# Kernel tuning notes

Measured on AMD Instinct MI355X. Metric: run time of the kernel, lower is better.

The kernel has to match this reference:

```python
"""Hybrid decoder trunk: DEPTH layers with Hymba-style parallel head groups.

Each layer (pre-RMSNorm, plain residual adds):
  h = h + 0.5 * SwiGLU_1(RMSNorm(h))                        # macaron half-step FFN (before mixing)
  n = RMSNorm(h); p = n @ W_in                              # ONE combined input projection
  columns of p -> [stick-breaking q,k,v | sliding-window GQA q,k,v]
  o_sb  = StickBreakingAttention(q_sb, k_sb, v_sb)          # 8 heads, strictly causal, no PE
  o_swa = SlidingWindowSinkGQA(q_sw, k_sw, v_sw) + T5 bias  # 8 q heads / 2 kv heads, window 128
  h = h + concat(RMSNorm(o_sb), RMSNorm(o_swa)) @ W_out     # ONE output projection
  h = h + 0.5 * SwiGLU_2(RMSNorm(h))                        # macaron half-step FFN (after mixing)
Final RMSNorm.

Inputs: x (BATCH, SEQ, D_MODEL) float32 plus parameters (see setup_inputs).
Output: (BATCH, SEQ, D_MODEL).
"""
import math
import jax, jax.numpy as jnp
from jax import lax

D_MODEL = 1024
BATCH = 8
SEQ = 2048
DEPTH = 2

HEAD_DIM = 64
SB_HEADS = 8
SWA_Q_HEADS = 8
SWA_KV_HEADS = 2
SWA_GROUP = SWA_Q_HEADS // SWA_KV_HEADS
WINDOW = 128
BLOCK = 128
N_BUCKETS = 32
MAX_DISTANCE = 128
D_FF = 2816
EPS = 1e-6
NEG_INF = -1e30

SB_WIDTH = SB_HEADS * HEAD_DIM
SWA_WIDTH = SWA_Q_HEADS * HEAD_DIM
KV_WIDTH = SWA_KV_HEADS * HEAD_DIM
MIX_WIDTH = SB_WIDTH + SWA_WIDTH
IN_WIDTH = 3 * SB_WIDTH + SWA_WIDTH + 2 * KV_WIDTH
SPLITS = (SB_WIDTH, 2 * SB_WIDTH, 3 * SB_WIDTH,
          3 * SB_WIDTH + SWA_WIDTH, 3 * SB_WIDTH + SWA_WIDTH + KV_WIDTH)


def rms_norm(x, g):
    xf = x.astype(jnp.float32)
    y = xf * lax.rsqrt(jnp.mean(xf * xf, axis=-1, keepdims=True) + EPS)
    return (y * g.astype(jnp.float32)).astype(x.dtype)


def swiglu(x, w_gu, w_down):
    gate, up = jnp.split(x @ w_gu, 2, axis=-1)
    return (jax.nn.silu(gate) * up) @ w_down


def t5_causal_bucket(dist):
    """T5 unidirectional bucket for non-negative distance t - s (int32)."""
    max_exact = N_BUCKETS // 2
    d = jnp.maximum(dist, 1).astype(jnp.float32)
    large = max_exact + (jnp.log(d / max_exact) / math.log(MAX_DISTANCE / max_exact)
                         * (N_BUCKETS - max_exact)).astype(jnp.int32)
    large = jnp.minimum(large, N_BUCKETS - 1)
    return jnp.where(dist < max_exact, dist, large)


def stick_breaking_attention(q, k, v):
    """q,k,v: (B,S,H,D) -> (B,S,H*D).
    A[t,s] = sigmoid(z_ts) * prod_{s<j<t} (1 - sigmoid(z_tj)), s < t only."""
    B, S = q.shape[:2]
    nblk = S // BLOCK
    outs = []
    for i in range(nblk):
        L = (i + 1) * BLOCK
        qi = q[:, i * BLOCK:L]
        z = jnp.einsum('bqhd,bkhd->bhqk', qi, k[:, :L],
                       preferred_element_type=jnp.float32) * (HEAD_DIM ** -0.5)
        t_pos = i * BLOCK + jnp.arange(BLOCK)[:, None]
        s_pos = jnp.arange(L)[None, :]
        causal = s_pos < t_pos
        neg_log_keep = jnp.where(causal, jax.nn.softplus(z), 0.0)
        suffix = lax.cumsum(neg_log_keep, axis=3, reverse=True) - neg_log_keep
        log_w = jax.nn.log_sigmoid(z) - suffix
        w = jnp.where(causal, jnp.exp(log_w), 0.0).astype(v.dtype)
        outs.append(jnp.einsum('bhqk,bkhd->bqhd', w, v[:, :L]))
    return jnp.concatenate(outs, axis=1).reshape(B, S, SB_WIDTH)


def sliding_window_sink_attention(q, k, v, sinks, rel_bias):
    """q: (B,S,Hq,D); k,v: (B,S,Hkv,D); sinks: (Hq,); rel_bias: (N_BUCKETS,Hq).
    Banded blocks: each 128-query block reads its own and the previous key block."""
    B, S = q.shape[:2]
    nblk = S // BLOCK
    qb = q.reshape(B, nblk, BLOCK, SWA_KV_HEADS, SWA_GROUP, HEAD_DIM)

    def band(t):
        tp = jnp.pad(t, ((0, 0), (BLOCK, 0), (0, 0), (0, 0)))
        prev = tp[:, :S].reshape(B, nblk, BLOCK, SWA_KV_HEADS, HEAD_DIM)
        cur = t.reshape(B, nblk, BLOCK, SWA_KV_HEADS, HEAD_DIM)
        return jnp.concatenate([prev, cur], axis=2)

    kb, vb = band(k), band(v)
    scores = jnp.einsum('bnqhgd,bnkhd->bnhgqk', qb, kb,
                        preferred_element_type=jnp.float32) * (HEAD_DIM ** -0.5)
    a = jnp.arange(BLOCK)[:, None]
    c = jnp.arange(2 * BLOCK)[None, :]
    dist = BLOCK + a - c
    bias = rel_bias.astype(jnp.float32)[t5_causal_bucket(jnp.maximum(dist, 0))]
    bias = bias.transpose(2, 0, 1).reshape(SWA_KV_HEADS, SWA_GROUP, BLOCK, 2 * BLOCK)
    in_band = (dist >= 0) & (dist < WINDOW)
    key_exists = (jnp.arange(nblk)[:, None] > 0) | (c >= BLOCK)
    mask = in_band[None] & key_exists[:, None, :]
    scores = jnp.where(mask[None, :, None, None], scores + bias, NEG_INF)
    sink = sinks.astype(jnp.float32).reshape(SWA_KV_HEADS, SWA_GROUP)[None, None, :, :, None, None]
    m = jnp.maximum(jnp.max(scores, axis=-1, keepdims=True), sink)
    p = jnp.exp(scores - m)
    p = (p / (jnp.sum(p, axis=-1, keepdims=True) + jnp.exp(sink - m))).astype(v.dtype)
    out = jnp.einsum('bnhgqk,bnkhd->bnqhgd', p, vb)
    return out.reshape(B, S, SWA_WIDTH)


def setup_inputs(seed: int = 0) -> dict:
    key = jax.random.key(seed)
    ks = jax.random.split(key, 16)
    f32 = jnp.float32

    def w(k, shape, fan_in):
        return jax.random.normal(k, shape, f32) * (fan_in ** -0.5)

    def gain(k, shape):
        return 1.0 + 0.02 * jax.random.normal(k, shape, f32)

    return {
        "x": jax.random.normal(ks[0], (BATCH, SEQ, D_MODEL), f32),
        "norm_ffn1": gain(ks[1], (DEPTH, D_MODEL)),
        "w_ffn1_gu": w(ks[2], (DEPTH, D_MODEL, 2 * D_FF), D_MODEL),
        "w_ffn1_down": w(ks[3], (DEPTH, D_FF, D_MODEL), D_FF),
        "norm_mix": gain(ks[4], (DEPTH, D_MODEL)),
        "w_in": w(ks[5], (DEPTH, D_MODEL, IN_WIDTH), D_MODEL),
        "sinks": 0.5 * jax.random.normal(ks[6], (DEPTH, SWA_Q_HEADS), f32),
        "norm_out_sb": gain(ks[7], (DEPTH, SB_WIDTH)),
        "norm_out_swa": gain(ks[8], (DEPTH, SWA_WIDTH)),
        "w_out": w(ks[9], (DEPTH, MIX_WIDTH, D_MODEL), MIX_WIDTH),
        "norm_ffn2": gain(ks[10], (DEPTH, D_MODEL)),
        "w_ffn2_gu": w(ks[11], (DEPTH, D_MODEL, 2 * D_FF), D_MODEL),
        "w_ffn2_down": w(ks[12], (DEPTH, D_FF, D_MODEL), D_FF),
        "rel_bias": 0.5 * jax.random.normal(ks[13], (N_BUCKETS, SWA_Q_HEADS), f32),
        "norm_final": gain(ks[14], (D_MODEL,)),
    }


def reference(x, norm_ffn1, w_ffn1_gu, w_ffn1_down, norm_mix, w_in, sinks,
              norm_out_sb, norm_out_swa, w_out, norm_ffn2, w_ffn2_gu, w_ffn2_down,
              rel_bias, norm_final):
    B, S, _ = x.shape
    h = x
    for l in range(DEPTH):
        h = h + 0.5 * swiglu(rms_norm(h, norm_ffn1[l]), w_ffn1_gu[l], w_ffn1_down[l])
        n = rms_norm(h, norm_mix[l])
        proj = n @ w_in[l]
        q_sb, k_sb, v_sb, q_sw, k_sw, v_sw = jnp.split(proj, SPLITS, axis=-1)
        o_sb = stick_breaking_attention(
            q_sb.reshape(B, S, SB_HEADS, HEAD_DIM),
            k_sb.reshape(B, S, SB_HEADS, HEAD_DIM),
            v_sb.reshape(B, S, SB_HEADS, HEAD_DIM))
        o_sw = sliding_window_sink_attention(
            q_sw.reshape(B, S, SWA_Q_HEADS, HEAD_DIM),
            k_sw.reshape(B, S, SWA_KV_HEADS, HEAD_DIM),
            v_sw.reshape(B, S, SWA_KV_HEADS, HEAD_DIM),
            sinks[l], rel_bias)
        mixed = jnp.concatenate([rms_norm(o_sb, norm_out_sb[l]),
                                 rms_norm(o_sw, norm_out_swa[l])], axis=-1)
        h = h + mixed @ w_out[l]
        h = h + 0.5 * swiglu(rms_norm(h, norm_ffn2[l]), w_ffn2_gu[l], w_ffn2_down[l])
    return rms_norm(h, norm_final)
```

## Files before the change

kernel.hip:

```cpp
#include <hip/hip_runtime.h>
#include <cstdio>
#include <cstdint>

namespace pg8 {
#define PG8_LAS __attribute__((address_space(3)))
typedef unsigned short bf16_t;
typedef short bf16x8 __attribute__((ext_vector_type(8)));
typedef float f32x4 __attribute__((ext_vector_type(4)));
typedef unsigned u32x4 __attribute__((ext_vector_type(4)));
constexpr int BM = 256, BK = 64, HALF = 128, HTB = HALF * BK * 2  , STAGE_BYTES = 8 * HTB, NXCD = 8, WGM = 8;

__host__ __device__ __forceinline__ int lds_byte(int r, int c) { const int st = (r >> 4) * 2 + (c >> 5), rr = r & 15, cc = c & 31, ob = rr * 64 + cc * 2; return st * 1024 + (ob ^ (((ob >> 9) & 1) << 5)); }
__host__ __device__ __forceinline__ void stage_rc(int b, int& R, int& C) { const int st = b / 1024, sb = b % 1024, swz = sb ^ (((sb >> 9) & 1) << 5); R = (st >> 1) * 16 + swz / 64; C = (st & 1) * 32 + (swz % 64) / 2; }
__host__ __device__ __forceinline__ int perm32(int rho) { const int n = rho >> 4, i = rho & 15; return 8 * (i >> 2) + 4 * n + (i & 3); }

struct Unit { int pm, pn; };
struct Gemm { const bf16_t* A; const bf16_t* Bt; int M, N, K; };

struct StaticOrder {
    int nM, nN, nwg, G, c;
    __host__ __device__ void init(int M, int N, int G_, int c_) { nM = M / BM; nN = N / BM; nwg = nM * nN; G = G_; c = c_; }
    __host__ __device__ bool next(int i, Unit& u) const {
        const long L = (long)i * G + c; if (L >= nwg) return false;
        int wgid = (int)L; { const int q = nwg / NXCD, r = nwg % NXCD, xcd = wgid % NXCD, off = wgid / NXCD; wgid = (xcd < r ? xcd * (q + 1) : r * (q + 1) + (xcd - r) * q) + off; }
        const int nig = WGM * nN, gid = wgid / nig, fm = gid * WGM, gsz = (nM - fm) < WGM ? (nM - fm) : WGM;
        u.pm = fm + ((wgid % nig) % gsz); u.pn = (wgid % nig) / gsz; return true;
    }
    __device__ __forceinline__ void a_ready(const Unit&) const {}
    __device__ __forceinline__ void done(const Unit&) const {}
};

__device__ __forceinline__ unsigned cvt_pk_bf16(float lo, float hi) { unsigned r; asm volatile("v_cvt_pk_bf16_f32 %0, %1, %2" : "=v"(r) : "v"(lo), "v"(hi)); return r; }
constexpr float RMS_EPS = 1e-6f;
__device__ __forceinline__ float row_rstd(const float* ssp, int row, float inv_n) { const f32x4 p = *(const f32x4*)(ssp + 4 * (size_t)row); return __builtin_amdgcn_rsqf(((p[0] + p[1]) + (p[2] + p[3])) * inv_n + RMS_EPS); }
__device__ __forceinline__ float silu_mul(float g, float u) { const float e = __builtin_amdgcn_exp2f(g * -1.4426950408889634f); return g * __builtin_amdgcn_rcpf(1.0f + e) * u; }

struct EpiSwiGLU {
    static constexpr bool PERM = true, AFTER_DRAIN = false;
    bf16_t* O; int ldc; const float* ssp;
    __device__ __forceinline__ void operator()(const f32x4 (&acc)[2][2][4][2], const Unit& u, int wr, int wc, int fr, int fq) const {
        const int row0 = u.pm * BM + wr * 64 + fr, col0 = u.pn * HALF + wc * 32 + 8 * fq;
#pragma unroll
        for (int ai = 0; ai < 2; ++ai)
#pragma unroll
            for (int m = 0; m < 4; ++m) { const int row = row0 + ai * HALF + m * 16; const float rs = row_rstd(ssp, row, 1.0f / 1024.0f);
                const f32x4 g0 = acc[ai][0][m][0] * rs, g1 = acc[ai][0][m][1] * rs, u0 = acc[ai][1][m][0] * rs, u1 = acc[ai][1][m][1] * rs;
                u32x4 w; w.x = cvt_pk_bf16(silu_mul(g0[0], u0[0]), silu_mul(g0[1], u0[1])); w.y = cvt_pk_bf16(silu_mul(g0[2], u0[2]), silu_mul(g0[3], u0[3]));
                w.z = cvt_pk_bf16(silu_mul(g1[0], u1[0]), silu_mul(g1[1], u1[1])); w.w = cvt_pk_bf16(silu_mul(g1[2], u1[2]), silu_mul(g1[3], u1[3]));
                *(u32x4*)(O + (size_t)row * ldc + col0) = w; }
    }
};
struct EpiProj {
    static constexpr bool PERM = true, AFTER_DRAIN = false;
    bf16_t* O; int ldc; const float* ssp; unsigned qmask; float qscale;
    __device__ __forceinline__ void operator()(const f32x4 (&acc)[2][2][4][2], const Unit& u, int wr, int wc, int fr, int fq) const {
        const int row0 = u.pm * BM + wr * 64 + fr, col0 = u.pn * BM + wc * 32 + 8 * fq;
        const float sc = ((qmask >> u.pn) & 1u) ? qscale : 1.0f;
#pragma unroll
        for (int ai = 0; ai < 2; ++ai)
#pragma unroll
            for (int m = 0; m < 4; ++m) { const int row = row0 + ai * HALF + m * 16; const float rs = row_rstd(ssp, row, 1.0f / 1024.0f) * sc;
#pragma unroll
                for (int bj = 0; bj < 2; ++bj) { const f32x4 v0 = acc[ai][bj][m][0] * rs, v1 = acc[ai][bj][m][1] * rs;
                    u32x4 w; w.x = cvt_pk_bf16(v0[0], v0[1]); w.y = cvt_pk_bf16(v0[2], v0[3]); w.z = cvt_pk_bf16(v1[0], v1[1]); w.w = cvt_pk_bf16(v1[2], v1[3]);
                    *(u32x4*)(O + (size_t)row * ldc + col0 + bj * HALF) = w; } }
    }
};
template <bool F32OUT> struct EpiRes {
    static constexpr bool PERM = true, AFTER_DRAIN = true;
    float* out; bf16_t* hb; float* ssp; float alpha;
    __device__ __forceinline__ void fused(f32x4 (&acc)[2][2][4][2], const Unit& u, int wr, int wc, int fr, int fq, PG8_LAS unsigned char* lds, int wid, int lane) const {
        PG8_LAS float* P = (PG8_LAS float*)lds;
        const int col0 = u.pn * BM + wc * 32 + 8 * fq;
#pragma unroll
        for (int ai = 0; ai < 2; ++ai)
#pragma unroll
            for (int m = 0; m < 4; ++m) { const int rl = ai * HALF + wr * 64 + m * 16 + fr; const size_t off = (size_t)(u.pm * BM + rl) * 1024 + col0; float s = 0.f;
#pragma unroll
                for (int bj = 0; bj < 2; ++bj) { const u32x4 b = *(const u32x4*)(hb + off + bj * HALF);
                    f32x4 v0, v1;
                    v0[0] = __uint_as_float(b.x << 16); v0[1] = __uint_as_float(b.x & 0xffff0000u); v0[2] = __uint_as_float(b.y << 16); v0[3] = __uint_as_float(b.y & 0xffff0000u);
                    v1[0] = __uint_as_float(b.z << 16); v1[1] = __uint_as_float(b.z & 0xffff0000u); v1[2] = __uint_as_float(b.w << 16); v1[3] = __uint_as_float(b.w & 0xffff0000u);
                    v0 = v0 + acc[ai][bj][m][0] * alpha; v1 = v1 + acc[ai][bj][m][1] * alpha;
                    if (F32OUT) { *(f32x4*)(out + off + bj * HALF) = v0; *(f32x4*)(out + off + bj * HALF + 4) = v1; }
                    else { u32x4 w; w.x = cvt_pk_bf16(v0[0], v0[1]); w.y = cvt_pk_bf16(v0[2], v0[3]); w.z = cvt_pk_bf16(v1[0], v1[1]); w.w = cvt_pk_bf16(v1[2], v1[3]);
                        *(u32x4*)(hb + off + bj * HALF) = w; }
                    s += (v0[0] * v0[0] + v0[1] * v0[1]) + (v0[2] * v0[2] + v0[3] * v0[3]) + (v1[0] * v1[0] + v1[1] * v1[1]) + (v1[2] * v1[2] + v1[3] * v1[3]); }
                s += __shfl_xor(s, 16); s += __shfl_xor(s, 32);
                if (fq == 0) P[rl * 4 + wc] = s; }
        asm volatile("s_waitcnt lgkmcnt(0)" ::: "memory"); __builtin_amdgcn_s_barrier(); asm volatile("" ::: "memory");
        const int t = wid * 64 + lane;
        if (t < 256) { const f32x4 p = *(const PG8_LAS f32x4*)(P + t * 4); ssp[(size_t)(u.pm * BM + t) * 4 + u.pn] = (p[0] + p[1]) + (p[2] + p[3]); }
        asm volatile("s_waitcnt lgkmcnt(0)" ::: "memory"); __builtin_amdgcn_s_barrier(); asm volatile("" ::: "memory");
    }
};

template <class Epi, class Sched, bool ALIGN_EPI = false, bool SP2 = false>
__device__ __forceinline__ void gemm_phase(PG8_LAS unsigned char* lds, const Gemm g, const Sched& S, const Epi& E) {
    int tid_ = threadIdx.x; asm volatile("" : "+v"(tid_));
    const int tid = tid_, wid = __builtin_amdgcn_readfirstlane(tid >> 6), lane = tid & 63, wr = wid >> 2, wc = wid & 3, fr = lane & 15, fq = lane >> 4;
    const int K = g.K, nt = K / BK;
    unsigned voffA[2], voffB[2];
#pragma unroll
    for (int i = 0; i < 2; ++i) { int R, C; stage_rc(tid * 16 + i * 8192, R, C); const int Rb = Epi::PERM ? ((R & ~31) + perm32(R & 31)) : R;
        voffA[i] = (unsigned)(R * K + C) * 2u; voffB[i] = (unsigned)(Rb * K + C) * 2u; }
    const size_t kstep = (size_t)(BK * 2);
    const size_t hstep = (size_t)HALF * K * 2;
    const size_t tstep = 2 * hstep;
    const unsigned ldsw = (unsigned)wid * 1024u;
    const int aoff = lds_byte(wr * 64 + fr, fq * 8), boff = lds_byte(wc * 32 + fr, fq * 8);
#define PG8_SA(b, h) (((b) * 2 + (h)) * HTB)
#define PG8_SB(b, h) ((4 + (b) * 2 + (h)) * HTB)
#define PG8_STAGE(bufoff, gbase, voff) do { _Pragma("unroll") for (int _i = 0; _i < 2; ++_i) \
        __builtin_amdgcn_global_load_lds((const unsigned*)((const char*)(gbase) + (voff)[_i]), (PG8_LAS unsigned*)(lds + (bufoff) + ldsw + _i * 8192), 16, 0, 0); } while (0)
#define PG8_LDA(dst, b, h) do { _Pragma("unroll") for (int m = 0; m < 4; ++m) _Pragma("unroll") for (int k = 0; k < 2; ++k) dst[m][k] = *(const PG8_LAS bf16x8*)(lds + PG8_SA(b, h) + aoff + m * 2048 + k * 1024); } while (0)
#define PG8_LDB(dst, b, h) do { _Pragma("unroll") for (int n = 0; n < 2; ++n) _Pragma("unroll") for (int k = 0; k < 2; ++k) dst[n][k] = *(const PG8_LAS bf16x8*)(lds + PG8_SB(b, h) + boff + n * 2048 + k * 1024); } while (0)
#define PG8_MMA(ai, bj, At, Bt) do { __builtin_amdgcn_s_setprio(1); _Pragma("unroll") for (int m = 0; m < 4; ++m) _Pragma("unroll") for (int n = 0; n < 2; ++n) _Pragma("unroll") for (int k = 0; k < 2; ++k) \
        acc[ai][bj][m][n] = __builtin_amdgcn_mfma_f32_16x16x32_bf16(Bt[n][k], At[m][k], acc[ai][bj][m][n], 0, 0, 0); __builtin_amdgcn_s_setprio(0); } while (0)
#define PG8_WAIT_V(n) asm volatile("s_waitcnt vmcnt(" #n ")" ::: "memory")
#define PG8_WAIT_L(n) asm volatile("s_waitcnt lgkmcnt(" #n ")" ::: "memory")
#define PG8_BAR __builtin_amdgcn_s_barrier()
#define PG8_SCHED __builtin_amdgcn_sched_barrier(0)
    Unit cur, nxt; int ui = 0;
    if (!S.next(0, cur)) return;
    f32x4 acc[2][2][4][2];
#pragma unroll
    for (int a = 0; a < 2; ++a)
#pragma unroll
        for (int b = 0; b < 2; ++b)
#pragma unroll
            for (int m = 0; m < 4; ++m)
#pragma unroll
                for (int n = 0; n < 2; ++n) acc[a][b][m][n] = (f32x4){0.f, 0.f, 0.f, 0.f};
    bf16x8 At[4][2], B0[2][2], B1[2][2];
    const char* cA = (const char*)g.A + (size_t)cur.pm * tstep; const char* cB = (const char*)g.Bt + (size_t)cur.pn * tstep;
    S.a_ready(cur);
    if constexpr (SP2) {
        PG8_STAGE(PG8_SB(0, 0), cB, voffB); PG8_STAGE(PG8_SB(0, 1), cB + hstep, voffB); PG8_STAGE(PG8_SA(0, 0), cA, voffA); PG8_STAGE(PG8_SA(0, 1), cA + hstep, voffA);
        if (wr == 1) PG8_BAR;
        PG8_WAIT_V(2); PG8_BAR;
        PG8_STAGE(PG8_SB(1, 0), cB + kstep, voffB); PG8_STAGE(PG8_SA(1, 0), cA + kstep, voffA); PG8_STAGE(PG8_SB(1, 1), cB + hstep + kstep, voffB);
        PG8_WAIT_V(6); PG8_BAR;
    } else {
        PG8_STAGE(PG8_SB(0, 0), cB, voffB); PG8_STAGE(PG8_SA(0, 0), cA, voffA); PG8_STAGE(PG8_SB(0, 1), cB + hstep, voffB); PG8_STAGE(PG8_SA(0, 1), cA + hstep, voffA);
        if (wr == 1) PG8_BAR;
        PG8_WAIT_V(4); PG8_BAR;
        PG8_STAGE(PG8_SB(1, 0), cB + kstep, voffB); PG8_STAGE(PG8_SA(1, 0), cA + kstep, voffA); PG8_STAGE(PG8_SB(1, 1), cB + hstep + kstep, voffB);
        PG8_WAIT_V(6); PG8_BAR;
    }
    for (;;) {
        const bool has_next = S.next(ui + 1, nxt);
        const char* nA = has_next ? (const char*)g.A + (size_t)nxt.pm * tstep : cA; const char* nB = has_next ? (const char*)g.Bt + (size_t)nxt.pn * tstep : cB;
        for (int t = 0; t < nt; t += 2) {
            const bool last = (t == nt - 2);
            const char* a1 = cA + (size_t)(t + 1) * kstep;
            const char* a2 = last ? nA : cA + (size_t)(t + 2) * kstep; const char* b2 = last ? nB : cB + (size_t)(t + 2) * kstep;
            const char* a3 = a2 + kstep; const char* b3 = b2 + kstep;
            if (last && has_next) S.a_ready(nxt);
            if constexpr (SP2) {
            PG8_LDB(B0, 0, 0); PG8_LDB(B1, 0, 1); PG8_SCHED; PG8_LDA(At, 0, 0); PG8_STAGE(PG8_SA(1, 1), a1 + hstep, voffA);
            PG8_WAIT_V(8); PG8_WAIT_L(0); PG8_BAR; PG8_MMA(0, 0, At, B0); PG8_MMA(0, 1, At, B1); PG8_BAR; PG8_SCHED;
            PG8_LDA(At, 0, 1); PG8_STAGE(PG8_SB(0, 0), b2, voffB); PG8_STAGE(PG8_SB(0, 1), b2 + hstep, voffB); PG8_STAGE(PG8_SA(0, 0), a2, voffA);
            PG8_WAIT_V(8); PG8_WAIT_L(0); PG8_BAR; PG8_MMA(1, 0, At, B0); PG8_MMA(1, 1, At, B1); PG8_BAR; PG8_SCHED;
            PG8_LDB(B0, 1, 0); PG8_LDB(B1, 1, 1); PG8_SCHED; PG8_LDA(At, 1, 0); PG8_STAGE(PG8_SA(0, 1), a2 + hstep, voffA);
            PG8_WAIT_V(8); PG8_WAIT_L(0); PG8_BAR; PG8_MMA(0, 0, At, B0); PG8_MMA(0, 1, At, B1); PG8_BAR; PG8_SCHED;
            PG8_LDA(At, 1, 1); PG8_STAGE(PG8_SB(1, 0), b3, voffB); PG8_STAGE(PG8_SB(1, 1), b3 + hstep, voffB); PG8_STAGE(PG8_SA(1, 0), a3, voffA);
            PG8_WAIT_V(8); PG8_WAIT_L(0); PG8_BAR; PG8_MMA(1, 0, At, B0); PG8_MMA(1, 1, At, B1); PG8_BAR; PG8_SCHED;
            } else {
            PG8_LDB(B0, 0, 0); PG8_SCHED; PG8_LDA(At, 0, 0); PG8_STAGE(PG8_SA(1, 1), a1 + hstep, voffA);
            PG8_WAIT_L(8); PG8_BAR; PG8_WAIT_L(0); PG8_MMA(0, 0, At, B0); PG8_BAR; PG8_SCHED;
            PG8_LDB(B1, 0, 1); PG8_STAGE(PG8_SB(0, 0), b2, voffB);
            PG8_BAR; PG8_WAIT_L(0); PG8_MMA(0, 1, At, B1); PG8_BAR;
            PG8_LDA(At, 0, 1); PG8_STAGE(PG8_SA(0, 0), a2, voffA);
            PG8_BAR; PG8_WAIT_L(0); PG8_MMA(1, 0, At, B0); PG8_BAR; PG8_SCHED;
            PG8_STAGE(PG8_SB(0, 1), b2 + hstep, voffB);
            PG8_WAIT_V(6); PG8_BAR; PG8_MMA(1, 1, At, B1); PG8_BAR;
            PG8_LDB(B0, 1, 0); PG8_SCHED; PG8_LDA(At, 1, 0); PG8_STAGE(PG8_SA(0, 1), a2 + hstep, voffA);
            PG8_WAIT_L(8); PG8_BAR; PG8_WAIT_L(0); PG8_MMA(0, 0, At, B0); PG8_BAR; PG8_SCHED;
            PG8_LDB(B1, 1, 1); PG8_STAGE(PG8_SB(1, 0), b3, voffB);
            PG8_BAR; PG8_WAIT_L(0); PG8_MMA(0, 1, At, B1); PG8_BAR;
            PG8_LDA(At, 1, 1); PG8_STAGE(PG8_SA(1, 0), a3, voffA);
            PG8_BAR; PG8_WAIT_L(0); PG8_MMA(1, 0, At, B0); PG8_BAR; PG8_SCHED;
            PG8_STAGE(PG8_SB(1, 1), b3 + hstep, voffB);
            PG8_WAIT_V(6); PG8_BAR; PG8_MMA(1, 1, At, B1); PG8_BAR;
            }
        }
        if constexpr (ALIGN_EPI) { if (wr == 0) PG8_BAR; }
        if constexpr (!Epi::AFTER_DRAIN) { E(acc, cur, wr, wc, fr, fq); S.done(cur); }
        if (!has_next) break;
#pragma unroll
        for (int a = 0; a < 2; ++a)
#pragma unroll
            for (int b = 0; b < 2; ++b)
#pragma unroll
                for (int m = 0; m < 4; ++m)
#pragma unroll
                    for (int n = 0; n < 2; ++n) acc[a][b][m][n] = (f32x4){0.f, 0.f, 0.f, 0.f};
        cur = nxt; cA = nA; cB = nB; ++ui;
        if constexpr (ALIGN_EPI) { if (wr == 1) PG8_BAR; }
    }
    PG8_WAIT_V(0);
    if constexpr (!ALIGN_EPI) { if (wr == 0) PG8_BAR; }
    PG8_BAR;
    if constexpr (Epi::AFTER_DRAIN) { E.fused(acc, cur, wr, wc, fr, fq, lds, wid, lane); S.done(cur); }
#undef PG8_SA
#undef PG8_SB
#undef PG8_STAGE
#undef PG8_LDA
#undef PG8_LDB
#undef PG8_MMA
#undef PG8_WAIT_V
#undef PG8_WAIT_L
#undef PG8_BAR
#undef PG8_SCHED
}
}


namespace att {
#define ALAS __attribute__((address_space(3)))
typedef unsigned short bf16_t;
typedef short bf16x8 __attribute__((ext_vector_type(8)));
typedef short s16x4 __attribute__((ext_vector_type(4)));
typedef float f32x16 __attribute__((ext_vector_type(16)));
typedef float f32x2_t __attribute__((ext_vector_type(2)));
typedef __bf16 bf16x2_t __attribute__((ext_vector_type(2)));
typedef unsigned u32x4 __attribute__((ext_vector_type(4)));
typedef unsigned u32x2 __attribute__((ext_vector_type(2)));
constexpr int SEQ = 2048, PJ = 2304, OC = 1024;
constexpr int C_QSB = 0, C_KSB = 512, C_VSB = 1024, C_QSW = 1536, C_KSW = 2048, C_VSW = 2176;
constexpr float LOG2E = 1.4426950408889634f;
constexpr float QSCALE = 0.125f * LOG2E;
constexpr float SB_EXIT = 64.0f;
__device__ __forceinline__ int crow(int r, int hh) { return (r & 3) + 8 * (r >> 2) + 4 * hh; }
__device__ __forceinline__ unsigned cvtpk(float lo, float hi) { f32x2_t v = {lo, hi}; bf16x2_t b = __builtin_convertvector(v, bf16x2_t); return __builtin_bit_cast(unsigned, b); }
__device__ __forceinline__ s16x4 vtr(const ALAS char* p) { typedef short v4i16_t __attribute__((ext_vector_type(4))); return __builtin_bit_cast(s16x4, __builtin_amdgcn_ds_read_tr16_b64_v4i16((ALAS v4i16_t*)p)); }
__device__ __forceinline__ float xhalf(float v) { return __shfl_xor(v, 32); }

struct VRegs { u32x4 v[4]; };
__device__ __forceinline__ void v_load(VRegs& R, const bf16_t* vtile, int lane) {
#pragma unroll
    for (int i = 0; i < 4; ++i) { const int id = i * 64 + lane, key = id >> 3, c = id & 7; R.v[i] = *(const u32x4*)(vtile + (size_t)key * PJ + c * 8); }
}
__device__ __forceinline__ void v_store(const VRegs& R, ALAS char* vl, int lane) {
#pragma unroll
    for (int i = 0; i < 4; ++i) { const int id = i * 64 + lane, key = id >> 3, c = id & 7; *(ALAS u32x4*)(vl + (c >> 2) * 2048 + key * 64 + (c & 3) * 16) = R.v[i]; }
}
__device__ __forceinline__ void pv_tile(f32x16& o0, f32x16& o1, const float (&w)[16], const ALAS char* vl, int lane) {
    const int hh = lane >> 5;
    const ALAS char* vb = vl + ((lane >> 4) & 1) * 32 + (lane & 3) * 8 + (4 * hh + ((lane & 15) >> 2)) * 64;
    u32x4 p0, p1;
    p0.x = cvtpk(w[0], w[1]); p0.y = cvtpk(w[2], w[3]); p0.z = cvtpk(w[4], w[5]); p0.w = cvtpk(w[6], w[7]);
    p1.x = cvtpk(w[8], w[9]); p1.y = cvtpk(w[10], w[11]); p1.z = cvtpk(w[12], w[13]); p1.w = cvtpk(w[14], w[15]);
    const bf16x8 pf0 = __builtin_bit_cast(bf16x8, p0), pf1 = __builtin_bit_cast(bf16x8, p1);
#define ATT_VFR(dt, s) ({ const s16x4 lo_ = vtr(vb + (dt) * 2048 + (s) * 1024), hi_ = vtr(vb + (dt) * 2048 + (s) * 1024 + 512); (bf16x8){lo_[0], lo_[1], lo_[2], lo_[3], hi_[0], hi_[1], hi_[2], hi_[3]}; })
    o0 = __builtin_amdgcn_mfma_f32_32x32x16_bf16(ATT_VFR(0, 0), pf0, o0, 0, 0, 0);
    o1 = __builtin_amdgcn_mfma_f32_32x32x16_bf16(ATT_VFR(1, 0), pf0, o1, 0, 0, 0);
    o0 = __builtin_amdgcn_mfma_f32_32x32x16_bf16(ATT_VFR(0, 1), pf1, o0, 0, 0, 0);
    o1 = __builtin_amdgcn_mfma_f32_32x32x16_bf16(ATT_VFR(1, 1), pf1, o1, 0, 0, 0);
#undef ATT_VFR
}
__device__ __forceinline__ void load_frag(bf16x8 (&f)[4], const bf16_t* p) {
#pragma unroll
    for (int d0 = 0; d0 < 4; ++d0) f[d0] = *(const bf16x8*)(p + 16 * d0);
}
__device__ __forceinline__ f32x16 qk_tile(const bf16x8 (&kf)[4], const bf16x8 (&qr)[4]) {
    f32x16 s = {};
#pragma unroll
    for (int d0 = 0; d0 < 4; ++d0) s = __builtin_amdgcn_mfma_f32_32x32x16_bf16(kf[d0], qr[d0], s, 0, 0, 0);
    return s;
}

__device__ __forceinline__ void sb_item(const bf16_t* proj, int b, int h, int qt, ALAS char* vl, f32x16& o0, f32x16& o1, int lane) {
    const int ql = lane & 31, hh = lane >> 5; const size_t rowb = (size_t)b * SEQ;
    bf16x8 qr[4]; load_frag(qr, proj + (rowb + 32 * qt + ql) * PJ + C_QSB + h * 64 + hh * 8);
    o0 = f32x16{}; o1 = f32x16{}; float R = 0.f;
    for (int kt = qt; kt >= 0; --kt) {
        bf16x8 kf[4]; load_frag(kf, proj + (rowb + 32 * kt + ql) * PJ + C_KSB + h * 64 + hh * 8);
        VRegs vr; v_load(vr, proj + (rowb + 32 * kt) * PJ + C_VSB + h * 64, lane);
        const f32x16 s = qk_tile(kf, qr);
        const bool diag = (kt == qt);
        float sp[16];
#pragma unroll
        for (int r = 0; r < 16; ++r) { const float z = s[r]; const float e = __builtin_amdgcn_exp2f(-__builtin_fabsf(z)); float v = __builtin_fmaxf(z, 0.f) + __builtin_amdgcn_logf(1.0f + e);
            if (diag && crow(r, hh) >= ql) v = 0.f; sp[r] = v; }
        float g[4], pg[4];
#pragma unroll
        for (int i = 0; i < 4; ++i) { g[i] = (sp[4 * i] + sp[4 * i + 1]) + (sp[4 * i + 2] + sp[4 * i + 3]); pg[i] = xhalf(g[i]); }
        const float T1 = g[1] + pg[1], T2 = g[2] + pg[2], T3 = g[3] + pg[3], T0 = g[0] + pg[0];
        float off[4]; off[3] = 0.f; off[2] = T3; off[1] = T3 + T2; off[0] = (T3 + T2) + T1;
        const float tot = off[0] + T0;
        float w[16];
#pragma unroll
        for (int i = 0; i < 4; ++i) { float c = R + off[i] + (hh == 0 ? pg[i] : 0.f);
#pragma unroll
            for (int j = 3; j >= 0; --j) { c += sp[4 * i + j]; float wv = __builtin_amdgcn_exp2f(s[4 * i + j] - c); if (diag && crow(4 * i + j, hh) >= ql) wv = 0.f; w[4 * i + j] = wv; } }
        R += tot;
        v_store(vr, vl, lane);
        pv_tile(o0, o1, w, vl, lane);
        if (__all(R > SB_EXIT)) break;
    }
}
__device__ __forceinline__ void swa_item(const bf16_t* proj, int b, int hq, int qt, ALAS char* vl, const ALAS float* tb, float sink2, f32x16& o0, f32x16& o1, int lane) {
    const int ql = lane & 31, hh = lane >> 5, kvh = hq >> 2; const size_t rowb = (size_t)b * SEQ;
    bf16x8 qr[4]; load_frag(qr, proj + (rowb + 32 * qt + ql) * PJ + C_QSW + hq * 64 + hh * 8);
    o0 = f32x16{}; o1 = f32x16{}; float m = sink2, l = 1.0f;
    for (int kt = (qt > 4 ? qt - 4 : 0); kt <= qt; ++kt) {
        bf16x8 kf[4]; load_frag(kf, proj + (rowb + 32 * kt + ql) * PJ + C_KSW + kvh * 64 + hh * 8);
        VRegs vr; v_load(vr, proj + (rowb + 32 * kt) * PJ + C_VSW + kvh * 64, lane);
        const f32x16 s = qk_tile(kf, qr);
        const int dbase = 32 * (qt - kt) + ql;
        float sc[16]; float mx = -1e30f;
#pragma unroll
        for (int r = 0; r < 16; ++r) { const int dist = dbase - crow(r, hh); const bool ok = (dist >= 0) && (dist < 128); const int idx = dist < 0 ? 0 : (dist > 127 ? 127 : dist);
            const float v = ok ? s[r] + tb[idx] : -1e30f; sc[r] = v; mx = __builtin_fmaxf(mx, v); }
        mx = __builtin_fmaxf(mx, xhalf(mx));
        const float mn = __builtin_fmaxf(m, mx), alpha = __builtin_amdgcn_exp2f(m - mn); m = mn;
        float w[16]; float ls = 0.f;
#pragma unroll
        for (int r = 0; r < 16; ++r) { w[r] = __builtin_amdgcn_exp2f(sc[r] - mn); ls += w[r]; }
        ls += xhalf(ls); l = l * alpha + ls;
        o0 *= alpha; o1 *= alpha;
        v_store(vr, vl, lane);
        pv_tile(o0, o1, w, vl, lane);
    }
    const float rl = 1.0f / l; o0 *= rl; o1 *= rl;
}
__device__ __forceinline__ void norm_store(f32x16& o0, f32x16& o1, bf16_t* ocat, int b, int qt, int colh, ALAS char* vl, ALAS float* ssb, int wid, int lane) {
    const int ql = lane & 31, hh = lane >> 5;
    float ss = 0.f;
#pragma unroll
    for (int r = 0; r < 16; ++r) ss += o0[r] * o0[r] + o1[r] * o1[r];
    ss += xhalf(ss);
    if (hh == 0) ssb[wid * 32 + ql] = ss;
    asm volatile("s_waitcnt lgkmcnt(0)" ::: "memory"); __builtin_amdgcn_s_barrier(); asm volatile("" ::: "memory");
    float tot = 0.f;
#pragma unroll
    for (int w8 = 0; w8 < 8; ++w8) tot += ssb[w8 * 32 + ql];
    const float rs = __builtin_amdgcn_rsqf(tot * (1.0f / 512.0f) + 1e-6f);
#pragma unroll
    for (int dt = 0; dt < 2; ++dt)
#pragma unroll
        for (int i = 0; i < 4; ++i) { const f32x16& o = dt ? o1 : o0; u32x2 pk; pk.x = cvtpk(o[4 * i] * rs, o[4 * i + 1] * rs); pk.y = cvtpk(o[4 * i + 2] * rs, o[4 * i + 3] * rs);
            *(ALAS u32x2*)(vl + ql * 128 + (((4 * dt + i) ^ (ql & 7)) << 4) + hh * 8) = pk; }
    asm volatile("s_waitcnt lgkmcnt(0)" ::: "memory");
    bf16_t* orow = ocat + ((size_t)b * SEQ + 32 * qt) * OC + colh;
#pragma unroll
    for (int i = 0; i < 4; ++i) { const int id = i * 64 + lane, row = id >> 3, c = id & 7; const u32x4 v = *(const ALAS u32x4*)(vl + row * 128 + ((c ^ (row & 7)) << 4));
        *(u32x4*)(orow + (size_t)row * OC + c * 8) = v; }
    asm volatile("s_waitcnt lgkmcnt(0)" ::: "memory");
}
constexpr int L_V = 0, L_SS = 32768, L_TB = 34816, L_END = 38912;
__device__ __forceinline__ void attn_phase(ALAS char* lds, const bf16_t* proj, bf16_t* ocat, const float* sinks, const float* rel_bias, int vcu, int wid, int lane) {
    ALAS char* vl = lds + L_V + wid * 4096; ALAS float* ssb = (ALAS float*)(lds + L_SS); ALAS float* tb = (ALAS float*)(lds + L_TB) + wid * 128;
#pragma unroll
    for (int i = 0; i < 2; ++i) { const int d = i * 64 + lane; int bk = d;
        if (d >= 16) { bk = 16 + (int)(__builtin_amdgcn_logf((float)d * (1.0f / 16.0f)) * (16.0f / 3.0f)); bk = bk > 31 ? 31 : bk; }
        tb[d] = rel_bias[bk * 8 + wid] * LOG2E; }
    const float sink2 = sinks[wid] * LOG2E;
    asm volatile("s_waitcnt lgkmcnt(0)" ::: "memory");
    const int b = vcu >> 5, p = vcu & 31;
    f32x16 o0, o1;
#pragma unroll 1
    for (int it = 0; it < 4; ++it) {
        const int qt = (it & 1) ? 63 - p : p;
        if (it < 2) sb_item(proj, b, wid, qt, vl, o0, o1, lane); else swa_item(proj, b, wid, qt, vl, tb, sink2, o0, o1, lane);
        norm_store(o0, o1, ocat, b, qt, (it < 2 ? 0 : 512) + wid * 64, vl, ssb + (it & 1) * 256, wid, lane);
    }
}
#undef ALAS
}

constexpr int NWAVES = 8;
#ifndef MK_PER_PHASE
#define MK_PER_PHASE 0
#endif
#ifndef MK_REPEAT
#define MK_REPEAT 0
#endif
constexpr int DEPTH = 2, BATCH = 8, SEQ = 2048, DM = 1024, M = BATCH * SEQ, DFF = 2816, NGU = 2 * DFF, NIN = 2304;
constexpr int N_PHASES = 2 + 7 * DEPTH;
constexpr size_t MiB = 1u << 20;
constexpr size_t WS_CTL = 0, CTL_ZERO_BYTES = 64 * 1024;
constexpr size_t WS_W = 1 * MiB;
constexpr size_t W_GU = (size_t)NGU * DM * 2, W_D = (size_t)DM * DFF * 2, W_IN = (size_t)NIN * DM * 2, W_OUT = (size_t)DM * DM * 2;
constexpr size_t WL_GU1 = 0, WL_D1 = WL_GU1 + W_GU, WL_IN = WL_D1 + W_D, WL_OUT = WL_IN + W_IN, WL_GU2 = WL_OUT + W_OUT, WL_D2 = WL_GU2 + W_GU, WL_SIZE = WL_D2 + W_D;
constexpr size_t WS_HB = WS_W + DEPTH * WL_SIZE;
constexpr size_t WS_ACT = WS_HB + (size_t)M * DM * 2;
constexpr size_t WS_OCAT = WS_ACT + (size_t)M * DFF * 2;
constexpr size_t WS_SSP = WS_OCAT + (size_t)M * DM * 2;
constexpr size_t WS_END = WS_SSP + (size_t)M * 16;
static_assert(WS_END <= 256 * MiB && WS_HB % 256 == 0 && WS_ACT % 256 == 0 && WS_OCAT % 256 == 0 && WS_SSP % 256 == 0, "d_ws map");
constexpr int CW_BAR = 1024;
constexpr int RING_OFF = 0, RING_BYTES = 131072, MISC_OFF = RING_BYTES + 320, LDS_BYTES = 147456;

#define GAS __attribute__((address_space(1)))
#define LAS __attribute__((address_space(3)))
typedef unsigned short bf16;
typedef unsigned v4u __attribute__((ext_vector_type(4)));
typedef float f32x4 __attribute__((ext_vector_type(4)));
#define LDS_WAIT() asm volatile("s_waitcnt lgkmcnt(0)" ::: "memory")
#define VM_WAIT() asm volatile("s_waitcnt vmcnt(0)" ::: "memory")
__device__ __forceinline__ unsigned f2bf(float f) { unsigned u = __builtin_bit_cast(unsigned, f); return (u + 0x7fffu + ((u >> 16) & 1u)) >> 16; }
__device__ __forceinline__ unsigned pk2(float lo, float hi) { return f2bf(lo) | (f2bf(hi) << 16); }
__device__ __forceinline__ float wave_sum(float v) {
#pragma unroll
    for (int o = 1; o < 64; o <<= 1) v += __shfl_xor(v, o);
    return v;
}

#define XB_TMO      128
#define XB_XCNT(j)  (256  + 64 * (j))
#define XB_XSUB(j)  (1280 + 64 * (j))
#define XB_XGEN(j)  (2304 + 64 * (j))
#define XB_TOP      3328
#define XB_TOPGEN   3392
#define XCD_BAR_WORDS 3456
#define XB_SPIN_CAP (1u << 18)

__device__ __forceinline__ unsigned xb_ld(unsigned* p)              { return __hip_atomic_load(p, __ATOMIC_RELAXED, __HIP_MEMORY_SCOPE_AGENT); }
__device__ __forceinline__ unsigned xb_add(unsigned* p, unsigned v) { return __hip_atomic_fetch_add(p, v, __ATOMIC_RELAXED, __HIP_MEMORY_SCOPE_AGENT); }
__device__ __forceinline__ unsigned xb_xcc_id() { return (unsigned)__builtin_amdgcn_s_getreg((3 << 11) | 20) & 0xFu; }
#define XB_SPIN(cond, bar) do { unsigned _sp = 0; while (cond) { __builtin_amdgcn_s_sleep(1); \
    if ((++_sp & 255u) == 0u) { if (xb_ld(&(bar)[XB_TMO])) break; if (_sp > XB_SPIN_CAP) { atomicAdd(&(bar)[XB_TMO], 1u); break; } } } } while (0)

struct XcdBarrier {
    unsigned* bar; unsigned x;
    volatile LAS unsigned* st;
};

__device__ __forceinline__ XcdBarrier xcd_barrier_post(unsigned* bar, volatile LAS unsigned* st) {
    XcdBarrier b; b.bar = bar; b.x = xb_xcc_id(); b.st = st;
    if (threadIdx.x == 0) (void)xb_add(&bar[XB_XCNT(b.x)], 1u);
    return b;
}
__device__ __forceinline__ void xcd_barrier_complete(unsigned* bar, unsigned x, unsigned& nloc, unsigned& nx) {
    const unsigned G = gridDim.x * gridDim.y * gridDim.z;
    unsigned sum, cnt, mine, sp = 0u;
    for (;;) {
        sum = 0u; cnt = 0u; mine = 0u;
#pragma unroll
        for (unsigned j = 0; j < 16; ++j) { const unsigned c = xb_ld(&bar[XB_XCNT(j)]); sum += c; cnt += (c > 0u) ? 1u : 0u; mine = (j == x) ? c : mine; }
        if (sum == G) break;
        __builtin_amdgcn_s_sleep(1);
        if ((++sp & 255u) == 0u) { if (xb_ld(&bar[XB_TMO])) break; if (sp > XB_SPIN_CAP) { atomicAdd(&bar[XB_TMO], 1u); break; } }
    }
    nloc = mine > 0u ? mine : 1u; nx = cnt > 0u ? cnt : 1u;
}

__device__ __forceinline__ void xcd_barrier(const XcdBarrier& b) {
    asm volatile("s_waitcnt vmcnt(0)" ::: "memory");
    __syncthreads();
    if (threadIdx.x == 0) {
        unsigned* bar = b.bar;
        __builtin_amdgcn_s_waitcnt(0);
        unsigned nloc = b.st[0], nx = b.st[1];
        if (nloc == 0u) { xcd_barrier_complete(bar, b.x, nloc, nx); b.st[0] = nloc; b.st[1] = nx; }
        const unsigned old = xb_add(&bar[XB_XSUB(b.x)], 1u);
        const unsigned gen = old / nloc;
        if (old + 1u == (gen + 1u) * nloc) {
            __builtin_amdgcn_fence(__ATOMIC_RELEASE, "agent");
            asm volatile("s_waitcnt vmcnt(0)" ::: "memory");
            const unsigned og = xb_add(&bar[XB_TOP], 1u);
            const unsigned tg = og / nx;
            if (og + 1u == (tg + 1u) * nx) xb_add(&bar[XB_TOPGEN], 1u);
            else XB_SPIN(xb_ld(&bar[XB_TOPGEN]) == tg, bar);
            __builtin_amdgcn_fence(__ATOMIC_ACQUIRE, "agent");
            xb_add(&bar[XB_XGEN(b.x)], 1u);
            asm volatile("s_waitcnt vmcnt(0)" ::: "memory");
        } else {
            XB_SPIN(xb_ld(&bar[XB_XGEN(b.x)]) == gen, bar);
            __builtin_amdgcn_fence(__ATOMIC_ACQUIRE, "agent");
            asm volatile("s_waitcnt vmcnt(0)" ::: "memory");
        }
    }
    __syncthreads();
}


__device__ __forceinline__ void p0_item(const float* W, int ldw, int src_col0, const float* gain, bf16* WT, int K, int dst_row0, int k0, LAS float* scr, int lane) {
#pragma unroll
    for (int i = 0; i < 8; ++i) { const int kk = i * 8 + (lane >> 3), c4 = (lane & 7) * 4; f32x4 v = *(const f32x4*)(W + (size_t)(k0 + kk) * ldw + src_col0 + c4);
        if (gain) v = v * gain[k0 + kk];
        LAS float* s = scr + kk * 33 + c4; s[0] = v[0]; s[1] = v[1]; s[2] = v[2]; s[3] = v[3]; }
    LDS_WAIT(); asm volatile("" ::: "memory");
    const int c = lane & 7;
#pragma unroll
    for (int j = 0; j < 4; ++j) { const int n = (lane >> 3) + 8 * j; const LAS float* s = scr + (8 * c) * 33 + n;
        v4u o; o.x = pk2(s[0 * 33], s[1 * 33]); o.y = pk2(s[2 * 33], s[3 * 33]); o.z = pk2(s[4 * 33], s[5 * 33]); o.w = pk2(s[6 * 33], s[7 * 33]);
        *(v4u*)(WT + (size_t)(dst_row0 + n) * K + k0 + 8 * c) = o; }
    LDS_WAIT(); asm volatile("" ::: "memory");
}
struct Args { const float* in[15]; float* out; unsigned char* ws; int ph_lo, ph_hi; };
__device__ __forceinline__ void p0_weights(const Args& a, LAS float* scr, int gw, int ngw, int lane) {
    constexpr int I_GU = (DM / 64) * (NGU / 32), I_D = (DFF / 64) * (DM / 32), I_IN = (DM / 64) * (NIN / 32), I_OUT = (DM / 64) * (DM / 32);
    constexpr int I_LAYER = 2 * I_GU + 2 * I_D + I_IN + I_OUT;
    for (int it = gw; it < DEPTH * I_LAYER; it += ngw) {
        const int l = it / I_LAYER; int r = it % I_LAYER;
        bf16* wl = (bf16*)(a.ws + WS_W + (size_t)l * WL_SIZE);
        if (r < 2 * I_GU) {
            const int f = r / I_GU; r %= I_GU; const int nb = r % (NGU / 32), kb = r / (NGU / 32), n0 = nb * 32, t = n0 >> 8, j = n0 & 255;
            const int src = (j < 128) ? (128 * t + j) : (DFF + 128 * t + (j - 128));
            p0_item(a.in[f ? 11 : 2] + (size_t)l * DM * NGU, NGU, src, a.in[f ? 10 : 1] + l * DM, (bf16*)((char*)wl + (f ? WL_GU2 : WL_GU1)), DM, n0, kb * 64, scr, lane); continue; }
        r -= 2 * I_GU;
        if (r < 2 * I_D) { const int f = r / I_D; r %= I_D; const int nb = r % (DM / 32), kb = r / (DM / 32);
            p0_item(a.in[f ? 12 : 3] + (size_t)l * DFF * DM, DM, nb * 32, nullptr, (bf16*)((char*)wl + (f ? WL_D2 : WL_D1)), DFF, nb * 32, kb * 64, scr, lane); continue; }
        r -= 2 * I_D;
        if (r < I_IN) { const int nb = r % (NIN / 32), kb = r / (NIN / 32);
            p0_item(a.in[5] + (size_t)l * DM * NIN, NIN, nb * 32, a.in[4] + l * DM, (bf16*)((char*)wl + WL_IN), DM, nb * 32, kb * 64, scr, lane); continue; }
        r -= I_IN;
        { const int nb = r % (DM / 32), kb = r / (DM / 32), k0 = kb * 64;
          const float* gain = (k0 < 512) ? (a.in[7] + l * 512 + k0) - k0 : (a.in[8] + l * 512 + (k0 - 512)) - k0;
          p0_item(a.in[9] + (size_t)l * DM * DM, DM, nb * 32, gain, (bf16*)((char*)wl + WL_OUT), DM, nb * 32, k0, scr, lane); }
    }
}
__device__ __forceinline__ void p0_rows(const float* x, bf16* hb, float* ssp, int gw, int ngw, int lane) {
    for (int m = gw; m < M; m += ngw) {
        const f32x4* xr = (const f32x4*)(x + (size_t)m * DM) + lane; f32x4 v[4]; float s = 0.f;
#pragma unroll
        for (int j = 0; j < 4; ++j) { v[j] = xr[64 * j]; s += (v[j][0] * v[j][0] + v[j][1] * v[j][1]) + (v[j][2] * v[j][2] + v[j][3] * v[j][3]); }
        s = wave_sum(s);
        unsigned long long* o8 = (unsigned long long*)(hb + (size_t)m * DM) + lane;
#pragma unroll
        for (int j = 0; j < 4; ++j) o8[64 * j] = (unsigned long long)pk2(v[j][0], v[j][1]) | ((unsigned long long)pk2(v[j][2], v[j][3]) << 32);
        if (lane == 0) *(f32x4*)(ssp + 4 * (size_t)m) = (f32x4){s, 0.f, 0.f, 0.f};
    }
}
__device__ __forceinline__ void final_rows(float* h, const float* ssp, const float* gain, int gw, int ngw, int lane) {
    f32x4 gv[4];
#pragma unroll
    for (int j = 0; j < 4; ++j) gv[j] = ((const f32x4*)gain)[lane + 64 * j];
    for (int m = gw; m < M; m += ngw) {
        const f32x4 p = *(const f32x4*)(ssp + 4 * (size_t)m); const float rs = __builtin_amdgcn_rsqf(((p[0] + p[1]) + (p[2] + p[3])) * (1.0f / DM) + 1e-6f);
        f32x4* hr = (f32x4*)(h + (size_t)m * DM) + lane;
#pragma unroll
        for (int j = 0; j < 4; ++j) { const f32x4 v = hr[64 * j]; hr[64 * j] = v * rs * gv[j]; }
    }
}

__global__ void __launch_bounds__(NWAVES * 64, 2) hymba_fwd(Args args) {
    extern __shared__ __attribute__((aligned(16))) unsigned char lds_raw[];
    LAS unsigned char* lds = (LAS unsigned char*)lds_raw;
    volatile LAS unsigned* MISC = (volatile LAS unsigned*)(lds + MISC_OFF);
    const int tid = threadIdx.x, lane = tid & 63, wave = __builtin_amdgcn_readfirstlane(tid >> 6);
    const int G = gridDim.x, bx = blockIdx.x, vcu = (G % 8 == 0) ? (bx % 8) * (G / 8) + bx / 8 : bx;
    unsigned char* ws = args.ws;
    for (int u = tid; u < (LDS_BYTES - RING_BYTES) / 4; u += NWAVES * 64) ((LAS unsigned*)(lds + RING_BYTES))[u] = 0u;
    __syncthreads();
    XcdBarrier bar; bar.bar = (unsigned*)(ws + WS_CTL) + CW_BAR; bar.x = 0; bar.st = nullptr;
    if (!MK_PER_PHASE) bar = xcd_barrier_post((unsigned*)(ws + WS_CTL) + CW_BAR, MISC + 8);
    const int lo = args.ph_lo, hi = args.ph_hi;
#define IN(k) (lo <= (k) && (k) < hi)
#define SEAM(k) do { if (IN(k) && IN((k) + 1)) { xcd_barrier(bar); if (MK_REPEAT & 64) xcd_barrier(bar); } } while (0)
#define REP(kind) for (int rep_ = ((MK_REPEAT >> (kind)) & 1); rep_ >= 0; --rep_)
    float* h = args.out;
    bf16* hb = (bf16*)(ws + WS_HB); bf16* act = (bf16*)(ws + WS_ACT); bf16* proj = (bf16*)(ws + WS_ACT); bf16* ocat = (bf16*)(ws + WS_OCAT); float* ssp = (float*)(ws + WS_SSP);
    const int gw = vcu * NWAVES + wave, ngw = G * NWAVES;

    REP(0) if (IN(0)) { p0_weights(args, (LAS float*)(lds + RING_OFF + wave * 16384), gw, ngw, lane); p0_rows(args.in[0], hb, ssp, gw, ngw, lane); SEAM(0); }

#pragma unroll 1
    for (int l = 0; l < DEPTH; ++l) {
        const int pb = 1 + 7 * l;
        const pg8::bf16_t* wl = (const pg8::bf16_t*)(ws + WS_W + (size_t)l * WL_SIZE);
#pragma unroll 1
        for (int f = 0; f < 2; ++f) {
            const int pf = pb + (f ? 5 : 0);
            REP(1) if (IN(pf)) {
                pg8::Gemm g{hb, (const pg8::bf16_t*)((const char*)wl + (f ? WL_GU2 : WL_GU1)), M, NGU, DM}; pg8::StaticOrder S; S.init(M, NGU, G, bx);
                pg8::EpiSwiGLU E{act, DFF, ssp};
                pg8::gemm_phase<pg8::EpiSwiGLU, pg8::StaticOrder, true, true>(lds + RING_OFF, g, S, E);
                SEAM(pf);
            }
            REP(2) if (IN(pf + 1)) {
                pg8::Gemm g{act, (const pg8::bf16_t*)((const char*)wl + (f ? WL_D2 : WL_D1)), M, DM, DFF}; pg8::StaticOrder S; S.init(M, DM, G, bx);
                if (l == DEPTH - 1 && f == 1) { pg8::EpiRes<true> E{h, hb, ssp, rep_ ? 0.0f : 0.5f}; pg8::gemm_phase<pg8::EpiRes<true>, pg8::StaticOrder, false, true>(lds + RING_OFF, g, S, E); }
                else { pg8::EpiRes<false> E{h, hb, ssp, rep_ ? 0.0f : 0.5f}; pg8::gemm_phase<pg8::EpiRes<false>, pg8::StaticOrder, false, true>(lds + RING_OFF, g, S, E); }
                SEAM(pf + 1);
            }
            if (f == 1) break;
            REP(3) if (IN(pb + 2)) {
                pg8::Gemm g{hb, (const pg8::bf16_t*)((const char*)wl + WL_IN), M, NIN, DM}; pg8::StaticOrder S; S.init(M, NIN, G, bx);
                pg8::EpiProj E{proj, NIN, ssp, 0xC3u, att::QSCALE};
                pg8::gemm_phase<pg8::EpiProj, pg8::StaticOrder, true, true>(lds + RING_OFF, g, S, E);
                SEAM(pb + 2);
            }
            REP(4) if (IN(pb + 3)) {
                int t_ = threadIdx.x; asm volatile("" : "+v"(t_));
                att::attn_phase((LAS char*)(lds + RING_OFF), proj, ocat, args.in[6] + l * 8, args.in[13], vcu, __builtin_amdgcn_readfirstlane(t_ >> 6), t_ & 63);
                SEAM(pb + 3);
            }
            REP(5) if (IN(pb + 4)) {
                pg8::Gemm g{ocat, (const pg8::bf16_t*)((const char*)wl + WL_OUT), M, DM, DM}; pg8::StaticOrder S; S.init(M, DM, G, bx);
                pg8::EpiRes<false> E{h, hb, ssp, rep_ ? 0.0f : 1.0f};
                pg8::gemm_phase<pg8::EpiRes<false>, pg8::StaticOrder, false, true>(lds + RING_OFF, g, S, E);
                SEAM(pb + 4);
            }
        }
    }
    if (IN(N_PHASES - 1)) final_rows(h, ssp, args.in[14], gw, ngw, lane);
#undef IN
#undef SEAM
}

extern "C" void kernel_launch(void* const* d_in, const int* in_sizes, int n_in, void* d_out, int out_size, void* d_ws, size_t ws_size, hipStream_t stream) {
    static int grid = 0;
    if (grid == 0) {
        if (n_in != 15 || in_sizes[0] != M * DM || out_size != M * DM || ws_size < WS_END) { fprintf(stderr, "kernel_launch: unexpected shapes (n_in %d, x %d, out %d, ws %zu); nothing launched\n", n_in, n_in > 0 ? in_sizes[0] : -1, out_size, ws_size); grid = -1; return; }
        int dev = 0, cus = 0, per_cu = 0;
        if (hipGetDevice(&dev) != hipSuccess || hipDeviceGetAttribute(&cus, hipDeviceAttributeMultiprocessorCount, dev) != hipSuccess) { grid = -1; return; }
        if (hipFuncSetAttribute((const void*)hymba_fwd, hipFuncAttributeMaxDynamicSharedMemorySize, LDS_BYTES) != hipSuccess) { fprintf(stderr, "kernel_launch: hipFuncSetAttribute failed\n"); grid = -1; return; }
        if (hipOccupancyMaxActiveBlocksPerMultiprocessor(&per_cu, (const void*)hymba_fwd, NWAVES * 64, LDS_BYTES) != hipSuccess || per_cu < 1) { fprintf(stderr, "kernel_launch: occupancy query says %d blocks per CU\n", per_cu); per_cu = 1; }
        (void)hipGetLastError();
        grid = cus;
        if (grid != 256) fprintf(stderr, "kernel_launch: %d CUs; this kernel is laid out for 256 (one 256x256 unit per workgroup in the N = 1024 GEMM phases)\n", grid);
    }
    if (grid < 0) return;
    Args a{};
    for (int i = 0; i < 15; ++i) a.in[i] = (const float*)d_in[i];
    a.out = (float*)d_out; a.ws = (unsigned char*)d_ws;
#if MK_PER_PHASE
    for (int p = 0; p < N_PHASES; ++p) { a.ph_lo = p; a.ph_hi = p + 1; hipLaunchKernelGGL(hymba_fwd, dim3(grid), dim3(NWAVES * 64), LDS_BYTES, stream, a); }
#else
    (void)hipMemsetAsync((char*)d_ws + WS_CTL, 0, CTL_ZERO_BYTES, stream);
    a.ph_lo = 0; a.ph_hi = N_PHASES;
    void* kargs[] = {&a};
    hipError_t e = hipLaunchCooperativeKernel((const void*)hymba_fwd, dim3(grid), dim3(NWAVES * 64), kargs, LDS_BYTES, stream);
    if (e != hipSuccess) fprintf(stderr, "kernel_launch: cooperative launch failed: %s (grid %d)\n", hipGetErrorString(e), grid);
#endif
}
```

Measured before the change: 1.440 ms.

## Split GEMM tail tiles into halves, prefetch attention KV, defer weight conversion

Several independent changes. The static GEMM scheduler now splits the final partial wave of tiles into half-M units so idle workgroups share the tail. Epilogues batch their row-rstd and residual loads up front. Attention K/V tiles are double-buffered in registers, and the next item's Q/K is prefetched while the previous output is normalised and stored. Weight fp32-to-bf16 conversion moves out of phase 0 into slack work on workgroups 128 and above after the SwiGLU and projection GEMMs. This hides conversion time behind compute, but it adds ordering dependencies and more register pressure.

```diff
diff --git a/kernel.hip b/kernel.hip
--- a/kernel.hip
+++ b/kernel.hip
@@ -14,14 +14,16 @@
 __host__ __device__ __forceinline__ void stage_rc(int b, int& R, int& C) { const int st = b / 1024, sb = b % 1024, swz = sb ^ (((sb >> 9) & 1) << 5); R = (st >> 1) * 16 + swz / 64; C = (st & 1) * 32 + (swz % 64) / 2; }
 __host__ __device__ __forceinline__ int perm32(int rho) { const int n = rho >> 4, i = rho & 15; return 8 * (i >> 2) + 4 * n + (i & 3); }
 
-struct Unit { int pm, pn; };
+struct Unit { int pm, pn, half; };
 struct Gemm { const bf16_t* A; const bf16_t* Bt; int M, N, K; };
 
 struct StaticOrder {
-    int nM, nN, nwg, G, c;
-    __host__ __device__ void init(int M, int N, int G_, int c_) { nM = M / BM; nN = N / BM; nwg = nM * nN; G = G_; c = c_; }
+    int nM, nN, nwg, G, c, nfr; bool halves;
+    __host__ __device__ void init(int M, int N, int G_, int c_) { nM = M / BM; nN = N / BM; nwg = nM * nN; G = G_; c = c_; nfr = nwg / G; const int R = nwg - nfr * G; halves = (R > 0) && !(R & 7) && (4 * R <= G); }
     __host__ __device__ bool next(int i, Unit& u) const {
-        const long L = (long)i * G + c; if (L >= nwg) return false;
+        long L = (long)i * G + c; u.half = 0;
+        if (i >= nfr) { const int R = nwg - nfr * G; if (i > nfr) return false;
+            if (halves) { if (c >= 2 * R) return false; L = (long)nfr * G + (c & 7) + 8 * (c >> 4); u.half = 1 + ((c >> 3) & 1); } else if (c >= R) return false; }
         int wgid = (int)L; { const int q = nwg / NXCD, r = nwg % NXCD, xcd = wgid % NXCD, off = wgid / NXCD; wgid = (xcd < r ? xcd * (q + 1) : r * (q + 1) + (xcd - r) * q) + off; }
         const int nig = WGM * nN, gid = wgid / nig, fm = gid * WGM, gsz = (nM - fm) < WGM ? (nM - fm) : WGM;
         u.pm = fm + ((wgid % nig) % gsz); u.pn = (wgid % nig) / gsz; return true;
@@ -33,17 +35,31 @@
 __device__ __forceinline__ unsigned cvt_pk_bf16(float lo, float hi) { unsigned r; asm volatile("v_cvt_pk_bf16_f32 %0, %1, %2" : "=v"(r) : "v"(lo), "v"(hi)); return r; }
 constexpr float RMS_EPS = 1e-6f;
 __device__ __forceinline__ float row_rstd(const float* ssp, int row, float inv_n) { const f32x4 p = *(const f32x4*)(ssp + 4 * (size_t)row); return __builtin_amdgcn_rsqf(((p[0] + p[1]) + (p[2] + p[3])) * inv_n + RMS_EPS); }
+__device__ __forceinline__ void row_rstd8(float (&rs)[2][4], const float* ssp, int row0, float sc, int hstride = HALF) {
+    f32x4 p[8];
+#pragma unroll
+    for (int i = 0; i < 8; ++i) p[i] = *(const f32x4*)(ssp + 4 * (size_t)(row0 + (i >> 2) * hstride + (i & 3) * 16));
+    asm volatile("" : "+v"(p[0]), "+v"(p[1]), "+v"(p[2]), "+v"(p[3]), "+v"(p[4]), "+v"(p[5]), "+v"(p[6]), "+v"(p[7]));
+#pragma unroll
+    for (int i = 0; i < 8; ++i) rs[i >> 2][i & 3] = __builtin_amdgcn_rsqf(((p[i][0] + p[i][1]) + (p[i][2] + p[i][3])) * (1.0f / 1024.0f) + RMS_EPS) * sc;
+}
 __device__ __forceinline__ float silu_mul(float g, float u) { const float e = __builtin_amdgcn_exp2f(g * -1.4426950408889634f); return g * __builtin_amdgcn_rcpf(1.0f + e) * u; }
 
 struct EpiSwiGLU {
     static constexpr bool PERM = true, AFTER_DRAIN = false;
     bf16_t* O; int ldc; const float* ssp;
     __device__ __forceinline__ void operator()(const f32x4 (&acc)[2][2][4][2], const Unit& u, int wr, int wc, int fr, int fq) const {
-        const int row0 = u.pm * BM + wr * 64 + fr, col0 = u.pn * HALF + wc * 32 + 8 * fq;
+        const int row0 = u.pm * BM + (u.half == 2 ? HALF : 0) + wr * 64 + fr, col0 = u.pn * HALF + wc * 32 + 8 * fq, nai = u.half ? 1 : 2;
+        float rsv[2][4];
 #pragma unroll
         for (int ai = 0; ai < 2; ++ai)
 #pragma unroll
-            for (int m = 0; m < 4; ++m) { const int row = row0 + ai * HALF + m * 16; const float rs = row_rstd(ssp, row, 1.0f / 1024.0f);
+            for (int m = 0; m < 4; ++m) rsv[ai][m] = 1.0f;
+        row_rstd8(rsv, ssp, row0, 1.0f, u.half ? 0 : HALF);
+#pragma unroll
+        for (int ai = 0; ai < 2; ++ai) if (ai < nai)
+#pragma unroll
+            for (int m = 0; m < 4; ++m) { const int row = row0 + ai * HALF + m * 16; const float rs = rsv[ai][m];
                 const f32x4 g0 = acc[ai][0][m][0] * rs, g1 = acc[ai][0][m][1] * rs, u0 = acc[ai][1][m][0] * rs, u1 = acc[ai][1][m][1] * rs;
                 u32x4 w; w.x = cvt_pk_bf16(silu_mul(g0[0], u0[0]), silu_mul(g0[1], u0[1])); w.y = cvt_pk_bf16(silu_mul(g0[2], u0[2]), silu_mul(g0[3], u0[3]));
                 w.z = cvt_pk_bf16(silu_mul(g1[0], u1[0]), silu_mul(g1[1], u1[1])); w.w = cvt_pk_bf16(silu_mul(g1[2], u1[2]), silu_mul(g1[3], u1[3]));
@@ -54,12 +70,18 @@
     static constexpr bool PERM = true, AFTER_DRAIN = false;
     bf16_t* O; int ldc; const float* ssp; unsigned qmask; float qscale;
     __device__ __forceinline__ void operator()(const f32x4 (&acc)[2][2][4][2], const Unit& u, int wr, int wc, int fr, int fq) const {
-        const int row0 = u.pm * BM + wr * 64 + fr, col0 = u.pn * BM + wc * 32 + 8 * fq;
+        const int row0 = u.pm * BM + (u.half == 2 ? HALF : 0) + wr * 64 + fr, col0 = u.pn * BM + wc * 32 + 8 * fq, nai = u.half ? 1 : 2;
         const float sc = ((qmask >> u.pn) & 1u) ? qscale : 1.0f;
+        float rsv[2][4];
 #pragma unroll
         for (int ai = 0; ai < 2; ++ai)
 #pragma unroll
-            for (int m = 0; m < 4; ++m) { const int row = row0 + ai * HALF + m * 16; const float rs = row_rstd(ssp, row, 1.0f / 1024.0f) * sc;
+            for (int m = 0; m < 4; ++m) rsv[ai][m] = 1.0f;
+        row_rstd8(rsv, ssp, row0, sc, u.half ? 0 : HALF);
+#pragma unroll
+        for (int ai = 0; ai < 2; ++ai) if (ai < nai)
+#pragma unroll
+            for (int m = 0; m < 4; ++m) { const int row = row0 + ai * HALF + m * 16; const float rs = rsv[ai][m];
 #pragma unroll
                 for (int bj = 0; bj < 2; ++bj) { const f32x4 v0 = acc[ai][bj][m][0] * rs, v1 = acc[ai][bj][m][1] * rs;
                     u32x4 w; w.x = cvt_pk_bf16(v0[0], v0[1]); w.y = cvt_pk_bf16(v0[2], v0[3]); w.z = cvt_pk_bf16(v1[0], v1[1]); w.w = cvt_pk_bf16(v1[2], v1[3]);
@@ -72,12 +94,19 @@
     __device__ __forceinline__ void fused(f32x4 (&acc)[2][2][4][2], const Unit& u, int wr, int wc, int fr, int fq, PG8_LAS unsigned char* lds, int wid, int lane) const {
         PG8_LAS float* P = (PG8_LAS float*)lds;
         const int col0 = u.pn * BM + wc * 32 + 8 * fq;
+        u32x4 bres[2][4][2];
 #pragma unroll
         for (int ai = 0; ai < 2; ++ai)
 #pragma unroll
+            for (int m = 0; m < 4; ++m)
+#pragma unroll
+                for (int bj = 0; bj < 2; ++bj) bres[ai][m][bj] = *(const u32x4*)(hb + (size_t)(u.pm * BM + ai * HALF + wr * 64 + m * 16 + fr) * 1024 + col0 + bj * HALF);
+#pragma unroll
+        for (int ai = 0; ai < 2; ++ai)
+#pragma unroll
             for (int m = 0; m < 4; ++m) { const int rl = ai * HALF + wr * 64 + m * 16 + fr; const size_t off = (size_t)(u.pm * BM + rl) * 1024 + col0; float s = 0.f;
 #pragma unroll
-                for (int bj = 0; bj < 2; ++bj) { const u32x4 b = *(const u32x4*)(hb + off + bj * HALF);
+                for (int bj = 0; bj < 2; ++bj) { const u32x4 b = bres[ai][m][bj];
                     f32x4 v0, v1;
                     v0[0] = __uint_as_float(b.x << 16); v0[1] = __uint_as_float(b.x & 0xffff0000u); v0[2] = __uint_as_float(b.y << 16); v0[3] = __uint_as_float(b.y & 0xffff0000u);
                     v1[0] = __uint_as_float(b.z << 16); v1[1] = __uint_as_float(b.z & 0xffff0000u); v1[2] = __uint_as_float(b.w << 16); v1[3] = __uint_as_float(b.w & 0xffff0000u);
@@ -133,10 +162,11 @@
 #pragma unroll
                 for (int n = 0; n < 2; ++n) acc[a][b][m][n] = (f32x4){0.f, 0.f, 0.f, 0.f};
     bf16x8 At[4][2], B0[2][2], B1[2][2];
-    const char* cA = (const char*)g.A + (size_t)cur.pm * tstep; const char* cB = (const char*)g.Bt + (size_t)cur.pn * tstep;
+    const char* cA = (const char*)g.A + (size_t)cur.pm * tstep + (cur.half == 2 ? hstep : 0); const char* cB = (const char*)g.Bt + (size_t)cur.pn * tstep;
+    size_t hsA = cur.half ? 0 : hstep;
     S.a_ready(cur);
     if constexpr (SP2) {
-        PG8_STAGE(PG8_SB(0, 0), cB, voffB); PG8_STAGE(PG8_SB(0, 1), cB + hstep, voffB); PG8_STAGE(PG8_SA(0, 0), cA, voffA); PG8_STAGE(PG8_SA(0, 1), cA + hstep, voffA);
+        PG8_STAGE(PG8_SB(0, 0), cB, voffB); PG8_STAGE(PG8_SB(0, 1), cB + hstep, voffB); PG8_STAGE(PG8_SA(0, 0), cA, voffA); PG8_STAGE(PG8_SA(0, 1), cA + hsA, voffA);
         if (wr == 1) PG8_BAR;
         PG8_WAIT_V(2); PG8_BAR;
         PG8_STAGE(PG8_SB(1, 0), cB + kstep, voffB); PG8_STAGE(PG8_SA(1, 0), cA + kstep, voffA); PG8_STAGE(PG8_SB(1, 1), cB + hstep + kstep, voffB);
@@ -150,7 +180,8 @@
     }
     for (;;) {
         const bool has_next = S.next(ui + 1, nxt);
-        const char* nA = has_next ? (const char*)g.A + (size_t)nxt.pm * tstep : cA; const char* nB = has_next ? (const char*)g.Bt + (size_t)nxt.pn * tstep : cB;
+        const char* nA = has_next ? (const char*)g.A + (size_t)nxt.pm * tstep + (nxt.half == 2 ? hstep : 0) : cA; const char* nB = has_next ? (const char*)g.Bt + (size_t)nxt.pn * tstep : cB;
+        const size_t hsN = has_next ? (nxt.half ? 0 : hstep) : hsA; const bool whole = (cur.half == 0);
         for (int t = 0; t < nt; t += 2) {
             const bool last = (t == nt - 2);
             const char* a1 = cA + (size_t)(t + 1) * kstep;
@@ -158,14 +189,14 @@
             const char* a3 = a2 + kstep; const char* b3 = b2 + kstep;
             if (last && has_next) S.a_ready(nxt);
             if constexpr (SP2) {
-            PG8_LDB(B0, 0, 0); PG8_LDB(B1, 0, 1); PG8_SCHED; PG8_LDA(At, 0, 0); PG8_STAGE(PG8_SA(1, 1), a1 + hstep, voffA);
+            PG8_LDB(B0, 0, 0); PG8_LDB(B1, 0, 1); PG8_SCHED; PG8_LDA(At, 0, 0); PG8_STAGE(PG8_SA(1, 1), a1 + hsA, voffA);
             PG8_WAIT_V(8); PG8_WAIT_L(0); PG8_BAR; PG8_MMA(0, 0, At, B0); PG8_MMA(0, 1, At, B1); PG8_BAR; PG8_SCHED;
             PG8_LDA(At, 0, 1); PG8_STAGE(PG8_SB(0, 0), b2, voffB); PG8_STAGE(PG8_SB(0, 1), b2 + hstep, voffB); PG8_STAGE(PG8_SA(0, 0), a2, voffA);
-            PG8_WAIT_V(8); PG8_WAIT_L(0); PG8_BAR; PG8_MMA(1, 0, At, B0); PG8_MMA(1, 1, At, B1); PG8_BAR; PG8_SCHED;
-            PG8_LDB(B0, 1, 0); PG8_LDB(B1, 1, 1); PG8_SCHED; PG8_LDA(At, 1, 0); PG8_STAGE(PG8_SA(0, 1), a2 + hstep, voffA);
+            PG8_WAIT_V(8); PG8_WAIT_L(0); PG8_BAR; if (whole) { PG8_MMA(1, 0, At, B0); PG8_MMA(1, 1, At, B1); } PG8_BAR; PG8_SCHED;
+            PG8_LDB(B0, 1, 0); PG8_LDB(B1, 1, 1); PG8_SCHED; PG8_LDA(At, 1, 0); PG8_STAGE(PG8_SA(0, 1), a2 + (last ? hsN : hsA), voffA);
             PG8_WAIT_V(8); PG8_WAIT_L(0); PG8_BAR; PG8_MMA(0, 0, At, B0); PG8_MMA(0, 1, At, B1); PG8_BAR; PG8_SCHED;
             PG8_LDA(At, 1, 1); PG8_STAGE(PG8_SB(1, 0), b3, voffB); PG8_STAGE(PG8_SB(1, 1), b3 + hstep, voffB); PG8_STAGE(PG8_SA(1, 0), a3, voffA);
-            PG8_WAIT_V(8); PG8_WAIT_L(0); PG8_BAR; PG8_MMA(1, 0, At, B0); PG8_MMA(1, 1, At, B1); PG8_BAR; PG8_SCHED;
+            PG8_WAIT_V(8); PG8_WAIT_L(0); PG8_BAR; if (whole) { PG8_MMA(1, 0, At, B0); PG8_MMA(1, 1, At, B1); } PG8_BAR; PG8_SCHED;
             } else {
             PG8_LDB(B0, 0, 0); PG8_SCHED; PG8_LDA(At, 0, 0); PG8_STAGE(PG8_SA(1, 1), a1 + hstep, voffA);
             PG8_WAIT_L(8); PG8_BAR; PG8_WAIT_L(0); PG8_MMA(0, 0, At, B0); PG8_BAR; PG8_SCHED;
@@ -196,7 +227,7 @@
                 for (int m = 0; m < 4; ++m)
 #pragma unroll
                     for (int n = 0; n < 2; ++n) acc[a][b][m][n] = (f32x4){0.f, 0.f, 0.f, 0.f};
-        cur = nxt; cA = nA; cB = nB; ++ui;
+        cur = nxt; cA = nA; cB = nB; hsA = hsN; ++ui;
         if constexpr (ALIGN_EPI) { if (wr == 1) PG8_BAR; }
     }
     PG8_WAIT_V(0);
@@ -271,58 +302,88 @@
     return s;
 }
 
-__device__ __forceinline__ void sb_item(const bf16_t* proj, int b, int h, int qt, ALAS char* vl, f32x16& o0, f32x16& o1, int lane) {
+struct KV { bf16x8 kf[4]; VRegs vr; };
+__device__ __forceinline__ void kv_load(KV& t, const bf16_t* kp, const bf16_t* vp, int lane) { load_frag(t.kf, kp); v_load(t.vr, vp, lane); asm volatile("" ::: "memory"); }
+
+__device__ __forceinline__ void sb_step(const KV& t, const bf16x8 (&qr)[4], bool diag, float& R, f32x16& o0, f32x16& o1, ALAS char* vl, int lane) {
+    const int ql = lane & 31, hh = lane >> 5;
+    const f32x16 s = qk_tile(t.kf, qr);
+    float sp[16];
+#pragma unroll
+    for (int r = 0; r < 16; ++r) { const float z = s[r]; const float e = __builtin_amdgcn_exp2f(-__builtin_fabsf(z)); float v = __builtin_fmaxf(z, 0.f) + __builtin_amdgcn_logf(1.0f + e);
+        if (diag && crow(r, hh) >= ql) v = 0.f; sp[r] = v; }
+    float g[4], pg[4];
+#pragma unroll
+    for (int i = 0; i < 4; ++i) { g[i] = (sp[4 * i] + sp[4 * i + 1]) + (sp[4 * i + 2] + sp[4 * i + 3]); pg[i] = xhalf(g[i]); }
+    const float T1 = g[1] + pg[1], T2 = g[2] + pg[2], T3 = g[3] + pg[3], T0 = g[0] + pg[0];
+    float off[4]; off[3] = 0.f; off[2] = T3; off[1] = T3 + T2; off[0] = (T3 + T2) + T1;
+    const float tot = off[0] + T0;
+    float w[16];
+#pragma unroll
+    for (int i = 0; i < 4; ++i) { float c = R + off[i] + (hh == 0 ? pg[i] : 0.f);
+#pragma unroll
+        for (int j = 3; j >= 0; --j) { c += sp[4 * i + j]; float wv = __builtin_amdgcn_exp2f(s[4 * i + j] - c); if (diag && crow(4 * i + j, hh) >= ql) wv = 0.f; w[4 * i + j] = wv; } }
+    R += tot;
+    v_store(t.vr, vl, lane);
+    pv_tile(o0, o1, w, vl, lane);
+}
+struct ItemIn { bf16x8 qr[4]; KV A; };
+__device__ __forceinline__ void sb_begin(ItemIn& in, const bf16_t* proj, int b, int h, int qt, int lane) {
     const int ql = lane & 31, hh = lane >> 5; const size_t rowb = (size_t)b * SEQ;
-    bf16x8 qr[4]; load_frag(qr, proj + (rowb + 32 * qt + ql) * PJ + C_QSB + h * 64 + hh * 8);
-    o0 = f32x16{}; o1 = f32x16{}; float R = 0.f;
-    for (int kt = qt; kt >= 0; --kt) {
-        bf16x8 kf[4]; load_frag(kf, proj + (rowb + 32 * kt + ql) * PJ + C_KSB + h * 64 + hh * 8);
-        VRegs vr; v_load(vr, proj + (rowb + 32 * kt) * PJ + C_VSB + h * 64, lane);
-        const f32x16 s = qk_tile(kf, qr);
-        const bool diag = (kt == qt);
-        float sp[16];
-#pragma unroll
-        for (int r = 0; r < 16; ++r) { const float z = s[r]; const float e = __builtin_amdgcn_exp2f(-__builtin_fabsf(z)); float v = __builtin_fmaxf(z, 0.f) + __builtin_amdgcn_logf(1.0f + e);
-            if (diag && crow(r, hh) >= ql) v = 0.f; sp[r] = v; }
-        float g[4], pg[4];
-#pragma unroll
-        for (int i = 0; i < 4; ++i) { g[i] = (sp[4 * i] + sp[4 * i + 1]) + (sp[4 * i + 2] + sp[4 * i + 3]); pg[i] = xhalf(g[i]); }
-        const float T1 = g[1] + pg[1], T2 = g[2] + pg[2], T3 = g[3] + pg[3], T0 = g[0] + pg[0];
-        float off[4]; off[3] = 0.f; off[2] = T3; off[1] = T3 + T2; off[0] = (T3 + T2) + T1;
-        const float tot = off[0] + T0;
-        float w[16];
-#pragma unroll
-        for (int i = 0; i < 4; ++i) { float c = R + off[i] + (hh == 0 ? pg[i] : 0.f);
-#pragma unroll
-            for (int j = 3; j >= 0; --j) { c += sp[4 * i + j]; float wv = __builtin_amdgcn_exp2f(s[4 * i + j] - c); if (diag && crow(4 * i + j, hh) >= ql) wv = 0.f; w[4 * i + j] = wv; } }
-        R += tot;
-        v_store(vr, vl, lane);
-        pv_tile(o0, o1, w, vl, lane);
-        if (__all(R > SB_EXIT)) break;
-    }
-}
-__device__ __forceinline__ void swa_item(const bf16_t* proj, int b, int hq, int qt, ALAS char* vl, const ALAS float* tb, float sink2, f32x16& o0, f32x16& o1, int lane) {
+    load_frag(in.qr, proj + (rowb + 32 * qt + ql) * PJ + C_QSB + h * 64 + hh * 8);
+    kv_load(in.A, proj + (rowb + ql + 32 * qt) * PJ + C_KSB + h * 64 + hh * 8, proj + (rowb + 32 * qt) * PJ + C_VSB + h * 64, lane);
+}
+__device__ __forceinline__ void sb_item(ItemIn& in, const bf16_t* proj, int b, int h, int qt, ALAS char* vl, f32x16& o0, f32x16& o1, int lane) {
+    const int ql = lane & 31, hh = lane >> 5; const size_t rowb = (size_t)b * SEQ;
+    const bf16_t* kbase = proj + (rowb + ql) * PJ + C_KSB + h * 64 + hh * 8; const bf16_t* vbase = proj + rowb * PJ + C_VSB + h * 64;
+    const bf16x8 (&qr)[4] = in.qr; KV& A = in.A; KV B;
+    o0 = f32x16{}; o1 = f32x16{}; float R = 0.f; int kt = qt;
+    for (;;) {
+        bool more = kt > 0; { const int kn = more ? kt - 1 : 0; kv_load(B, kbase + (size_t)(32 * kn) * PJ, vbase + (size_t)(32 * kn) * PJ, lane); }
+        sb_step(A, qr, kt == qt, R, o0, o1, vl, lane);
+        if (!more || __all(R > SB_EXIT)) break;
+        --kt; more = kt > 0; { const int kn = more ? kt - 1 : 0; kv_load(A, kbase + (size_t)(32 * kn) * PJ, vbase + (size_t)(32 * kn) * PJ, lane); }
+        sb_step(B, qr, false, R, o0, o1, vl, lane);
+        if (!more || __all(R > SB_EXIT)) break;
+        --kt;
+    }
+}
+__device__ __forceinline__ void swa_step(const KV& t, const bf16x8 (&qr)[4], int dbase, const ALAS float* tb, float& m, float& l, f32x16& o0, f32x16& o1, ALAS char* vl, int lane) {
+    const int hh = lane >> 5;
+    const f32x16 s = qk_tile(t.kf, qr);
+    float sc[16]; float mx = -1e30f;
+#pragma unroll
+    for (int r = 0; r < 16; ++r) { const int dist = dbase - crow(r, hh); const int idx = dist < 0 ? 0 : (dist > 127 ? 127 : dist); const float bv = tb[idx];
+        float v = s[r] + bv; v = (dist == idx) ? v : -1e30f; sc[r] = v; mx = __builtin_fmaxf(mx, v); }
+    mx = __builtin_fmaxf(mx, xhalf(mx));
+    const float mn = __builtin_fmaxf(m, mx), alpha = __builtin_amdgcn_exp2f(m - mn); m = mn;
+    float w[16]; float ls = 0.f;
+#pragma unroll
+    for (int r = 0; r < 16; ++r) { w[r] = __builtin_amdgcn_exp2f(sc[r] - mn); ls += w[r]; }
+    ls += xhalf(ls); l = l * alpha + ls;
+    o0 *= alpha; o1 *= alpha;
+    v_store(t.vr, vl, lane);
+    pv_tile(o0, o1, w, vl, lane);
+}
+__device__ __forceinline__ void swa_begin(ItemIn& in, const bf16_t* proj, int b, int hq, int qt, int lane) {
+    const int ql = lane & 31, hh = lane >> 5, kvh = hq >> 2; const size_t rowb = (size_t)b * SEQ; const int kt = (qt > 4 ? qt - 4 : 0);
+    load_frag(in.qr, proj + (rowb + 32 * qt + ql) * PJ + C_QSW + hq * 64 + hh * 8);
+    kv_load(in.A, proj + (rowb + ql + 32 * kt) * PJ + C_KSW + kvh * 64 + hh * 8, proj + (rowb + 32 * kt) * PJ + C_VSW + kvh * 64, lane);
+}
+__device__ __forceinline__ void swa_item(ItemIn& in, const bf16_t* proj, int b, int hq, int qt, ALAS char* vl, const ALAS float* tb, float sink2, f32x16& o0, f32x16& o1, int lane) {
     const int ql = lane & 31, hh = lane >> 5, kvh = hq >> 2; const size_t rowb = (size_t)b * SEQ;
-    bf16x8 qr[4]; load_frag(qr, proj + (rowb + 32 * qt + ql) * PJ + C_QSW + hq * 64 + hh * 8);
+    const bf16_t* kbase = proj + (rowb + ql) * PJ + C_KSW + kvh * 64 + hh * 8; const bf16_t* vbase = proj + rowb * PJ + C_VSW + kvh * 64;
+    const bf16x8 (&qr)[4] = in.qr; KV& A = in.A; KV B;
+    int kt = (qt > 4 ? qt - 4 : 0);
     o0 = f32x16{}; o1 = f32x16{}; float m = sink2, l = 1.0f;
-    for (int kt = (qt > 4 ? qt - 4 : 0); kt <= qt; ++kt) {
-        bf16x8 kf[4]; load_frag(kf, proj + (rowb + 32 * kt + ql) * PJ + C_KSW + kvh * 64 + hh * 8);
-        VRegs vr; v_load(vr, proj + (rowb + 32 * kt) * PJ + C_VSW + kvh * 64, lane);
-        const f32x16 s = qk_tile(kf, qr);
-        const int dbase = 32 * (qt - kt) + ql;
-        float sc[16]; float mx = -1e30f;
-#pragma unroll
-        for (int r = 0; r < 16; ++r) { const int dist = dbase - crow(r, hh); const bool ok = (dist >= 0) && (dist < 128); const int idx = dist < 0 ? 0 : (dist > 127 ? 127 : dist);
-            const float v = ok ? s[r] + tb[idx] : -1e30f; sc[r] = v; mx = __builtin_fmaxf(mx, v); }
-        mx = __builtin_fmaxf(mx, xhalf(mx));
-        const float mn = __builtin_fmaxf(m, mx), alpha = __builtin_amdgcn_exp2f(m - mn); m = mn;
-        float w[16]; float ls = 0.f;
-#pragma unroll
-        for (int r = 0; r < 16; ++r) { w[r] = __builtin_amdgcn_exp2f(sc[r] - mn); ls += w[r]; }
-        ls += xhalf(ls); l = l * alpha + ls;
-        o0 *= alpha; o1 *= alpha;
-        v_store(vr, vl, lane);
-        pv_tile(o0, o1, w, vl, lane);
+    for (;;) {
+        bool more = kt < qt; { const int kn = more ? kt + 1 : qt; kv_load(B, kbase + (size_t)(32 * kn) * PJ, vbase + (size_t)(32 * kn) * PJ, lane); }
+        swa_step(A, qr, 32 * (qt - kt) + ql, tb, m, l, o0, o1, vl, lane);
+        if (!more) break;
+        ++kt; more = kt < qt; { const int kn = more ? kt + 1 : qt; kv_load(A, kbase + (size_t)(32 * kn) * PJ, vbase + (size_t)(32 * kn) * PJ, lane); }
+        swa_step(B, qr, 32 * (qt - kt) + ql, tb, m, l, o0, o1, vl, lane);
+        if (!more) break;
+        ++kt;
     }
     const float rl = 1.0f / l; o0 *= rl; o1 *= rl;
 }
@@ -359,14 +420,20 @@
         tb[d] = rel_bias[bk * 8 + wid] * LOG2E; }
     const float sink2 = sinks[wid] * LOG2E;
     asm volatile("s_waitcnt lgkmcnt(0)" ::: "memory");
-    const int b = vcu >> 5, p = vcu & 31;
-    f32x16 o0, o1;
-#pragma unroll 1
-    for (int it = 0; it < 4; ++it) {
-        const int qt = (it & 1) ? 63 - p : p;
-        if (it < 2) sb_item(proj, b, wid, qt, vl, o0, o1, lane); else swa_item(proj, b, wid, qt, vl, tb, sink2, o0, o1, lane);
-        norm_store(o0, o1, ocat, b, qt, (it < 2 ? 0 : 512) + wid * 64, vl, ssb + (it & 1) * 256, wid, lane);
-    }
+    const int b = vcu >> 5, p = vcu & 31, qa = p, qb = 63 - p;
+    f32x16 o0, o1; ItemIn in;
+    sb_begin(in, proj, b, wid, qa, lane);
+    sb_item(in, proj, b, wid, qa, vl, o0, o1, lane);
+    sb_begin(in, proj, b, wid, qb, lane);
+    norm_store(o0, o1, ocat, b, qa, wid * 64, vl, ssb, wid, lane);
+    sb_item(in, proj, b, wid, qb, vl, o0, o1, lane);
+    swa_begin(in, proj, b, wid, qa, lane);
+    norm_store(o0, o1, ocat, b, qb, wid * 64, vl, ssb + 256, wid, lane);
+    swa_item(in, proj, b, wid, qa, vl, tb, sink2, o0, o1, lane);
+    swa_begin(in, proj, b, wid, qb, lane);
+    norm_store(o0, o1, ocat, b, qa, 512 + wid * 64, vl, ssb, wid, lane);
+    swa_item(in, proj, b, wid, qb, vl, tb, sink2, o0, o1, lane);
+    norm_store(o0, o1, ocat, b, qb, 512 + wid * 64, vl, ssb + 256, wid, lane);
 }
 #undef ALAS
 }
@@ -492,27 +559,25 @@
     LDS_WAIT(); asm volatile("" ::: "memory");
 }
 struct Args { const float* in[15]; float* out; unsigned char* ws; int ph_lo, ph_hi; };
-__device__ __forceinline__ void p0_weights(const Args& a, LAS float* scr, int gw, int ngw, int lane) {
-    constexpr int I_GU = (DM / 64) * (NGU / 32), I_D = (DFF / 64) * (DM / 32), I_IN = (DM / 64) * (NIN / 32), I_OUT = (DM / 64) * (DM / 32);
-    constexpr int I_LAYER = 2 * I_GU + 2 * I_D + I_IN + I_OUT;
-    for (int it = gw; it < DEPTH * I_LAYER; it += ngw) {
-        const int l = it / I_LAYER; int r = it % I_LAYER;
-        bf16* wl = (bf16*)(a.ws + WS_W + (size_t)l * WL_SIZE);
-        if (r < 2 * I_GU) {
-            const int f = r / I_GU; r %= I_GU; const int nb = r % (NGU / 32), kb = r / (NGU / 32), n0 = nb * 32, t = n0 >> 8, j = n0 & 255;
-            const int src = (j < 128) ? (128 * t + j) : (DFF + 128 * t + (j - 128));
-            p0_item(a.in[f ? 11 : 2] + (size_t)l * DM * NGU, NGU, src, a.in[f ? 10 : 1] + l * DM, (bf16*)((char*)wl + (f ? WL_GU2 : WL_GU1)), DM, n0, kb * 64, scr, lane); continue; }
-        r -= 2 * I_GU;
-        if (r < 2 * I_D) { const int f = r / I_D; r %= I_D; const int nb = r % (DM / 32), kb = r / (DM / 32);
-            p0_item(a.in[f ? 12 : 3] + (size_t)l * DFF * DM, DM, nb * 32, nullptr, (bf16*)((char*)wl + (f ? WL_D2 : WL_D1)), DFF, nb * 32, kb * 64, scr, lane); continue; }
-        r -= 2 * I_D;
-        if (r < I_IN) { const int nb = r % (NIN / 32), kb = r / (NIN / 32);
-            p0_item(a.in[5] + (size_t)l * DM * NIN, NIN, nb * 32, a.in[4] + l * DM, (bf16*)((char*)wl + WL_IN), DM, nb * 32, kb * 64, scr, lane); continue; }
-        r -= I_IN;
-        { const int nb = r % (DM / 32), kb = r / (DM / 32), k0 = kb * 64;
-          const float* gain = (k0 < 512) ? (a.in[7] + l * 512 + k0) - k0 : (a.in[8] + l * 512 + (k0 - 512)) - k0;
-          p0_item(a.in[9] + (size_t)l * DM * DM, DM, nb * 32, gain, (bf16*)((char*)wl + WL_OUT), DM, nb * 32, k0, scr, lane); }
-    }
+__device__ __forceinline__ int wmat_items(int kind) { return kind == 0 || kind == 4 ? (DM / 64) * (NGU / 32) : kind == 1 || kind == 5 ? (DFF / 64) * (DM / 32) : kind == 2 ? (DM / 64) * (NIN / 32) : (DM / 64) * (DM / 32); }
+__device__ __forceinline__ void convert_item(const Args& a, int mat, int r, LAS float* scr, int lane) {
+    const int l = mat / 6, kind = mat % 6;
+    bf16* wl = (bf16*)(a.ws + WS_W + (size_t)l * WL_SIZE);
+    if (kind == 0 || kind == 4) {
+        const int f = kind == 4; const int nb = r % (NGU / 32), kb = r / (NGU / 32), n0 = nb * 32, t = n0 >> 8, jj = n0 & 255;
+        const int src = (jj < 128) ? (128 * t + jj) : (DFF + 128 * t + (jj - 128));
+        p0_item(a.in[f ? 11 : 2] + (size_t)l * DM * NGU, NGU, src, a.in[f ? 10 : 1] + l * DM, (bf16*)((char*)wl + (f ? WL_GU2 : WL_GU1)), DM, n0, kb * 64, scr, lane);
+    } else if (kind == 1 || kind == 5) { const int f = kind == 5; const int nb = r % (DM / 32), kb = r / (DM / 32);
+        p0_item(a.in[f ? 12 : 3] + (size_t)l * DFF * DM, DM, nb * 32, nullptr, (bf16*)((char*)wl + (f ? WL_D2 : WL_D1)), DFF, nb * 32, kb * 64, scr, lane);
+    } else if (kind == 2) { const int nb = r % (NIN / 32), kb = r / (NIN / 32);
+        p0_item(a.in[5] + (size_t)l * DM * NIN, NIN, nb * 32, a.in[4] + l * DM, (bf16*)((char*)wl + WL_IN), DM, nb * 32, kb * 64, scr, lane);
+    } else { const int nb = r % (DM / 32), kb = r / (DM / 32), k0 = kb * 64;
+        const float* gain = (k0 < 512) ? (a.in[7] + l * 512 + k0) - k0 : (a.in[8] + l * 512 + (k0 - 512)) - k0;
+        p0_item(a.in[9] + (size_t)l * DM * DM, DM, nb * 32, gain, (bf16*)((char*)wl + WL_OUT), DM, nb * 32, k0, scr, lane); }
+}
+__device__ __forceinline__ void convert_job(const Args& a, int m0, int m1, int w, int nw, LAS float* scr, int lane) {
+    for (int mat = m0; mat < m1; ++mat) { const int n = wmat_items(mat % 6);
+        for (int it = w; it < n; it += nw) convert_item(a, mat, it, scr, lane); }
 }
 __device__ __forceinline__ void p0_rows(const float* x, bf16* hb, float* ssp, int gw, int ngw, int lane) {
     for (int m = gw; m < M; m += ngw) {
@@ -557,7 +622,8 @@
     bf16* hb = (bf16*)(ws + WS_HB); bf16* act = (bf16*)(ws + WS_ACT); bf16* proj = (bf16*)(ws + WS_ACT); bf16* ocat = (bf16*)(ws + WS_OCAT); float* ssp = (float*)(ws + WS_SSP);
     const int gw = vcu * NWAVES + wave, ngw = G * NWAVES;
 
-    REP(0) if (IN(0)) { p0_weights(args, (LAS float*)(lds + RING_OFF + wave * 16384), gw, ngw, lane); p0_rows(args.in[0], hb, ssp, gw, ngw, lane); SEAM(0); }
+    REP(0) if (IN(0)) { convert_job(args, 0, 1, gw, ngw, (LAS float*)(lds + RING_OFF + wave * 16384), lane); p0_rows(args.in[0], hb, ssp, gw, ngw, lane); SEAM(0); }
+#define SLACK_JOB(m0, m1) do { if (bx >= 128) { int t_ = threadIdx.x; asm volatile("" : "+v"(t_)); const int wv_ = __builtin_amdgcn_readfirstlane(t_ >> 6); convert_job(args, (m0), (m1), (bx - 128) * NWAVES + wv_, 128 * NWAVES, (LAS float*)(lds + RING_OFF + wv_ * 16384), t_ & 63); } } while (0)
 
 #pragma unroll 1
     for (int l = 0; l < DEPTH; ++l) {
@@ -570,6 +636,7 @@
                 pg8::Gemm g{hb, (const pg8::bf16_t*)((const char*)wl + (f ? WL_GU2 : WL_GU1)), M, NGU, DM}; pg8::StaticOrder S; S.init(M, NGU, G, bx);
                 pg8::EpiSwiGLU E{act, DFF, ssp};
                 pg8::gemm_phase<pg8::EpiSwiGLU, pg8::StaticOrder, true, true>(lds + RING_OFF, g, S, E);
+                if (rep_ == 0) { if (f == 0) SLACK_JOB(6 * l + 1, 6 * l + 4); else if (l + 1 < DEPTH) SLACK_JOB(6 * l + 5, 6 * l + 7); else SLACK_JOB(6 * l + 5, 6 * l + 6); }
                 SEAM(pf);
             }
             REP(2) if (IN(pf + 1)) {
@@ -583,6 +650,7 @@
                 pg8::Gemm g{hb, (const pg8::bf16_t*)((const char*)wl + WL_IN), M, NIN, DM}; pg8::StaticOrder S; S.init(M, NIN, G, bx);
                 pg8::EpiProj E{proj, NIN, ssp, 0xC3u, att::QSCALE};
                 pg8::gemm_phase<pg8::EpiProj, pg8::StaticOrder, true, true>(lds + RING_OFF, g, S, E);
+                if (rep_ == 0) SLACK_JOB(6 * l + 4, 6 * l + 5);
                 SEAM(pb + 2);
             }
             REP(4) if (IN(pb + 3)) {
```

Result: faster. 1.375 ms (-4.5%).
